# Optimization experiments

Measured on AMD Instinct MI355X. Metric: run time of the kernel, lower is better.

The kernel has to match this reference:

```python
"""One inference step (1 layer) of a hybrid decoder with parallel head groups (Hymba-style).

Per layer, over the residual stream x:
  h   = RMSNorm(x)
  [q|k|v|z|xBC|dt] = h @ w_in   (one combined input projection; columns partitioned among head groups)
  attention group : QK-norm, sliding-window (128) GQA with learned per-head sinks and a shared T5
                    relative-position bias (32 causal log buckets), in banded 128-query blocks
  SSD group       : causal depthwise conv(4)+SiLU on x/B/C, Mamba-2 SSD chunked scan (8 B/C groups),
                    D skip, SiLU(z) output gate with gated RMSNorm
  x   = x + concat(attn, ssd) @ w_out
  x   = x + ConvFFN(RMSNorm(x)):  (SiLU(causal_dwconv3(h W_gate)) * h W_up) W_down

Inputs:
  x_prompt (BATCH, SEQ, D_MODEL)          positions 0..SEQ-1
  x_sample (DEC_BATCH, DEC_SEQ, D_MODEL)  positions PAST_LEN..PAST_LEN+DEC_SEQ-1
  state_attn_k, state_attn_v (DEPTH, DEC_BATCH, WINDOW, KV_HEADS, HEAD_DIM)  last WINDOW k/v rows
  state_ssm      (DEPTH, DEC_BATCH, SSD_HEADS, SSD_HEAD_DIM, SSD_STATE)     SSD recurrent state
  state_ssd_conv (DEPTH, DEC_BATCH, SSD_CONV-1, CONV_DIM)                   last raw x/B/C rows
  state_ffn_conv (DEPTH, DEC_BATCH, FFN_CONV-1, D_FF)                       last gate-branch rows
  then weights (per-layer arrays carry a leading DEPTH axis; rel_bias is shared by all layers).

Returns the tuple
  (y_prompt (BATCH,SEQ,D_MODEL), y_sample (DEC_BATCH,DEC_SEQ,D_MODEL),
   p_attn_k, p_attn_v (DEPTH,BATCH,WINDOW,KV_HEADS,HEAD_DIM), p_ssm (DEPTH,BATCH,SSD_HEADS,SSD_HEAD_DIM,SSD_STATE),
   p_ssd_conv (DEPTH,BATCH,SSD_CONV-1,CONV_DIM), p_ffn_conv (DEPTH,BATCH,FFN_CONV-1,D_FF),
   s_attn_k, s_attn_v, s_ssm, s_ssd_conv, s_ffn_conv  (same layouts with DEC_BATCH))
"""
import math
import jax, jax.numpy as jnp
from jax import lax
import numpy as np

D_MODEL = 4096
BATCH = 4
SEQ = 2048
DEPTH = 1
DEC_BATCH = 128
DEC_SEQ = 8
PAST_LEN = 8192

HEAD_DIM = 128
ATTN_HEADS = D_MODEL // (2 * HEAD_DIM)
KV_HEADS = ATTN_HEADS // 4
Q_PER_KV = ATTN_HEADS // KV_HEADS
ATTN_WIDTH = ATTN_HEADS * HEAD_DIM
WINDOW = 128
BLOCK = 128
N_BUCKETS = 32
MAX_DISTANCE = 128
SSD_HEAD_DIM = 64
SSD_HEADS = D_MODEL // (2 * SSD_HEAD_DIM)
SSD_WIDTH = SSD_HEADS * SSD_HEAD_DIM
SSD_GROUPS = 8
HEADS_PER_GROUP = SSD_HEADS // SSD_GROUPS
SSD_STATE = 128
SSD_CONV = 4
SSD_CHUNK = 128
CONV_DIM = SSD_WIDTH + 2 * SSD_GROUPS * SSD_STATE
MIX_WIDTH = ATTN_WIDTH + SSD_WIDTH
IN_DIM = ATTN_WIDTH + 2 * KV_HEADS * HEAD_DIM + SSD_WIDTH + CONV_DIM + SSD_HEADS
D_FF = (8 * D_MODEL // 3 + 255) // 256 * 256
FFN_CONV = 3
EPS = 1e-6


def _rms(x, w):
    xf = x.astype(jnp.float32)
    y = xf * lax.rsqrt(jnp.mean(xf * xf, axis=-1, keepdims=True) + EPS)
    return (y * w.astype(jnp.float32)).astype(x.dtype)


def _causal_dwconv(x, prev, w, b):
    """x (B,L,C), prev (B,K-1,C) rows preceding x, w (K,C), b (C). Returns y (B,L,C), last K-1 rows."""
    K = w.shape[0]
    L = x.shape[1]
    xp = jnp.concatenate([prev.astype(x.dtype), x], axis=1)
    y = b + w[0] * xp[:, 0:L]
    for t in range(1, K):
        y = y + w[t] * xp[:, t:t + L]
    return y, xp[:, L:]


def _t5_bucket(dist):
    """Causal T5 bucketing of dist = query_pos - key_pos (int32)."""
    n = jnp.maximum(dist, 0)
    max_exact = N_BUCKETS // 2
    nf = jnp.maximum(n, 1).astype(jnp.float32)
    large = max_exact + (jnp.log(nf / max_exact) / math.log(MAX_DISTANCE / max_exact)
                         * (N_BUCKETS - max_exact)).astype(jnp.int32)
    large = jnp.minimum(large, N_BUCKETS - 1)
    return jnp.where(n < max_exact, n, large)


def _attend(q, k, v, dist, valid, sinks, rel_bias):
    """q (B,N,Lq,KV,G,Dh); k,v (B,N,Lk,KV,Dh); dist (1,Lq,Lk); valid (N|1,Lq,Lk)."""
    n, lq, lk = dist.shape
    bias = rel_bias.astype(jnp.float32)[_t5_bucket(dist)].reshape(n, lq, lk, KV_HEADS, Q_PER_KV)
    bias = jnp.transpose(bias, (0, 3, 4, 1, 2))
    s = jnp.einsum("bnqhgd,bnshd->bnhgqs", q, k, preferred_element_type=jnp.float32)
    s = s * (HEAD_DIM ** -0.5) + bias[None]
    s = jnp.where(valid[None, :, None, None], s, -jnp.inf)
    sink = sinks.astype(jnp.float32).reshape(1, 1, KV_HEADS, Q_PER_KV, 1, 1)
    m = jnp.maximum(jnp.max(s, axis=-1, keepdims=True), sink)
    p = jnp.exp(s - m)
    probs = p / (jnp.sum(p, axis=-1, keepdims=True) + jnp.exp(sink - m))
    return jnp.einsum("bnhgqs,bnshd->bnqhgd", probs.astype(v.dtype), v)


def _attn_prompt(q, k, v, sinks, rel_bias):
    """Banded blocks: each 128-query block reads its own and the previous key block."""
    b, L = q.shape[:2]
    nb = L // BLOCK
    qb = q.reshape(b, nb, BLOCK, KV_HEADS, Q_PER_KV, HEAD_DIM)

    def band(t):
        cur = t.reshape(b, nb, BLOCK, KV_HEADS, HEAD_DIM)
        prev = jnp.concatenate([jnp.zeros_like(cur[:, :1]), cur[:, :-1]], axis=1)
        return jnp.concatenate([prev, cur], axis=2)

    i = jnp.arange(BLOCK)[:, None]
    j = jnp.arange(2 * BLOCK)[None, :]
    dist = (i + BLOCK - j)[None]
    kpos = jnp.arange(nb)[:, None, None] * BLOCK - BLOCK + j[None]
    valid = (dist >= 0) & (dist < WINDOW) & (kpos >= 0)
    o = _attend(qb, band(k), band(v), dist, valid, sinks, rel_bias)
    return o.reshape(b, L, ATTN_WIDTH)


def _attn_sample(q, k, v, win_k, win_v, sinks, rel_bias):
    """New tokens read the WINDOW-row buffer (positions PAST_LEN-WINDOW..) plus themselves."""
    b, L = q.shape[:2]
    keys = jnp.concatenate([win_k.astype(k.dtype), k], axis=1)
    vals = jnp.concatenate([win_v.astype(v.dtype), v], axis=1)
    i = jnp.arange(L)[:, None]
    j = jnp.arange(WINDOW + L)[None, :]
    dist = (i + WINDOW - j)[None]
    kpos = PAST_LEN - WINDOW + j
    valid = (dist >= 0) & (dist < WINDOW) & (kpos[None] >= 0)
    o = _attend(q.reshape(b, 1, L, KV_HEADS, Q_PER_KV, HEAD_DIM), keys[:, None], vals[:, None],
                dist, valid, sinks, rel_bias)
    return o.reshape(b, L, ATTN_WIDTH), keys[:, -WINDOW:], vals[:, -WINDOW:]


def _ssd(x, dt, A, Bm, Cm, h0):
    """Mamba-2 SSD, chunked (exact per-token recurrence).
    x (b,L,H,P), dt (b,L,H), A (H) negative, Bm/Cm (b,L,G,N), h0 (b,H,P,N); all float32."""
    b, L = x.shape[:2]
    Q = SSD_CHUNK if L % SSD_CHUNK == 0 else L
    nc = L // Q
    G, Hg, P, N = SSD_GROUPS, HEADS_PER_GROUP, SSD_HEAD_DIM, SSD_STATE
    xc = x.reshape(b, nc, Q, G, Hg, P)
    dtc = dt.reshape(b, nc, Q, G, Hg)
    Bc = Bm.reshape(b, nc, Q, G, N)
    Cc = Cm.reshape(b, nc, Q, G, N)
    acs = jnp.cumsum(dtc * A.reshape(G, Hg), axis=2)
    xdt = xc * dtc[..., None]
    at = jnp.moveaxis(acs, 2, -1)
    seg = at[..., :, None] - at[..., None, :]
    causal = jnp.tril(jnp.ones((Q, Q), dtype=bool))
    Lmat = jnp.exp(jnp.where(causal, seg, -jnp.inf))
    cb = jnp.einsum("bclgn,bcsgn->bcgls", Cc, Bc)
    y_diag = jnp.einsum("bcgls,bcghls,bcsghp->bclghp", cb, Lmat, xdt)
    decay_end = jnp.exp(acs[:, :, -1:] - acs)
    st = jnp.einsum("bclgn,bclgh,bclghp->bcghpn", Bc, decay_end, xdt)
    chunk_decay = jnp.exp(acs[:, :, -1])

    def step(h, inp):
        s_c, d_c = inp
        return d_c[..., None, None] * h + s_c, h

    hT, h_in = lax.scan(step, h0.reshape(b, G, Hg, P, N),
                        (jnp.moveaxis(st, 1, 0), jnp.moveaxis(chunk_decay, 1, 0)))
    h_in = jnp.moveaxis(h_in, 0, 1)
    y_off = jnp.einsum("bclgn,bcghpn,bclgh->bclghp", Cc, h_in, jnp.exp(acs))
    y = (y_diag + y_off).reshape(b, L, SSD_HEADS, P)
    return y, hT.reshape(b, SSD_HEADS, P, N)


def _layer(x, win_k, win_v, ssm_h, ssd_prev, ffn_prev, rel_bias,
           mix_norm_w, w_in, q_norm_w, k_norm_w, attn_sinks, ssd_conv_w, ssd_conv_b,
           ssd_dt_bias, ssd_A_log, ssd_D, ssd_norm_w, w_out,
           ffn_norm_w, w_gate, w_up, ffn_conv_w, ffn_conv_b, w_down):
    b, L, _ = x.shape
    h = _rms(x, mix_norm_w)
    proj = h @ w_in
    offs = np.cumsum([ATTN_WIDTH, KV_HEADS * HEAD_DIM, KV_HEADS * HEAD_DIM, SSD_WIDTH, CONV_DIM])
    q, k, v, z, xbc, dt = jnp.split(proj, [int(o) for o in offs], axis=-1)

    q = _rms(q.reshape(b, L, ATTN_HEADS, HEAD_DIM), q_norm_w)
    k = _rms(k.reshape(b, L, KV_HEADS, HEAD_DIM), k_norm_w)
    v = v.reshape(b, L, KV_HEADS, HEAD_DIM)
    if win_k is None:
        attn = _attn_prompt(q, k, v, attn_sinks, rel_bias)
        new_k, new_v = k[:, -WINDOW:], v[:, -WINDOW:]
    else:
        attn, new_k, new_v = _attn_sample(q, k, v, win_k, win_v, attn_sinks, rel_bias)

    xbc_c, new_conv = _causal_dwconv(xbc, ssd_prev, ssd_conv_w, ssd_conv_b)
    xbc_c = jax.nn.silu(xbc_c).astype(jnp.float32)
    xs, Bm, Cm = jnp.split(xbc_c, [SSD_WIDTH, SSD_WIDTH + SSD_GROUPS * SSD_STATE], axis=-1)
    xs = xs.reshape(b, L, SSD_HEADS, SSD_HEAD_DIM)
    dtv = jax.nn.softplus(dt.astype(jnp.float32) + ssd_dt_bias.astype(jnp.float32))
    A = -jnp.exp(ssd_A_log.astype(jnp.float32))
    y, hT = _ssd(xs, dtv, A, Bm.reshape(b, L, SSD_GROUPS, SSD_STATE),
                 Cm.reshape(b, L, SSD_GROUPS, SSD_STATE), ssm_h.astype(jnp.float32))
    y = (y + ssd_D.astype(jnp.float32)[:, None] * xs).reshape(b, L, SSD_WIDTH)
    y = _rms(y * jax.nn.silu(z.astype(jnp.float32)), ssd_norm_w).astype(x.dtype)

    x = x + jnp.concatenate([attn.astype(x.dtype), y], axis=-1) @ w_out

    h2 = _rms(x, ffn_norm_w)
    g = h2 @ w_gate
    u = h2 @ w_up
    gc, new_ffn = _causal_dwconv(g, ffn_prev, ffn_conv_w, ffn_conv_b)
    x = x + (jax.nn.silu(gc) * u) @ w_down
    return x, new_k, new_v, hT.astype(x.dtype), new_conv, new_ffn


def setup_inputs(seed: int = 0) -> dict:
    key = jax.random.key(seed)
    ks = jax.random.split(key, 32)
    f32 = jnp.float32
    nrm = lambda k, shape, s=1.0: (jax.random.normal(k, shape, f32) * s)
    dt0 = jnp.exp(jax.random.uniform(ks[20], (DEPTH, SSD_HEADS), f32) * (math.log(0.1) - math.log(0.001))
                  + math.log(0.001))
    return {
        "x_prompt": nrm(ks[0], (BATCH, SEQ, D_MODEL)),
        "x_sample": nrm(ks[1], (DEC_BATCH, DEC_SEQ, D_MODEL)),
        "state_attn_k": nrm(ks[2], (DEPTH, DEC_BATCH, WINDOW, KV_HEADS, HEAD_DIM)),
        "state_attn_v": nrm(ks[3], (DEPTH, DEC_BATCH, WINDOW, KV_HEADS, HEAD_DIM)),
        "state_ssm": nrm(ks[4], (DEPTH, DEC_BATCH, SSD_HEADS, SSD_HEAD_DIM, SSD_STATE), 0.5),
        "state_ssd_conv": nrm(ks[5], (DEPTH, DEC_BATCH, SSD_CONV - 1, CONV_DIM)),
        "state_ffn_conv": nrm(ks[6], (DEPTH, DEC_BATCH, FFN_CONV - 1, D_FF)),
        "rel_bias": nrm(ks[7], (N_BUCKETS, ATTN_HEADS), 0.5),
        "mix_norm_w": 1.0 + nrm(ks[8], (DEPTH, D_MODEL), 0.02),
        "w_in": nrm(ks[9], (DEPTH, D_MODEL, IN_DIM), D_MODEL ** -0.5),
        "q_norm_w": 1.0 + nrm(ks[10], (DEPTH, HEAD_DIM), 0.02),
        "k_norm_w": 1.0 + nrm(ks[11], (DEPTH, HEAD_DIM), 0.02),
        "attn_sinks": nrm(ks[12], (DEPTH, ATTN_HEADS), 0.5),
        "ssd_conv_w": nrm(ks[13], (DEPTH, SSD_CONV, CONV_DIM), SSD_CONV ** -0.5),
        "ssd_conv_b": nrm(ks[14], (DEPTH, CONV_DIM), 0.01),
        "ssd_dt_bias": dt0 + jnp.log(-jnp.expm1(-dt0)),
        "ssd_A_log": jnp.log(jax.random.uniform(ks[15], (DEPTH, SSD_HEADS), f32, 1.0, 16.0)),
        "ssd_D": 1.0 + nrm(ks[16], (DEPTH, SSD_HEADS), 0.1),
        "ssd_norm_w": 1.0 + nrm(ks[17], (DEPTH, SSD_WIDTH), 0.02),
        "w_out": nrm(ks[18], (DEPTH, MIX_WIDTH, D_MODEL), MIX_WIDTH ** -0.5),
        "ffn_norm_w": 1.0 + nrm(ks[19], (DEPTH, D_MODEL), 0.02),
        "w_gate": nrm(ks[21], (DEPTH, D_MODEL, D_FF), D_MODEL ** -0.5),
        "w_up": nrm(ks[22], (DEPTH, D_MODEL, D_FF), D_MODEL ** -0.5),
        "ffn_conv_w": nrm(ks[23], (DEPTH, FFN_CONV, D_FF), FFN_CONV ** -0.5),
        "ffn_conv_b": nrm(ks[24], (DEPTH, D_FF), 0.01),
        "w_down": nrm(ks[25], (DEPTH, D_FF, D_MODEL), D_FF ** -0.5),
    }


def reference(x_prompt, x_sample, state_attn_k, state_attn_v, state_ssm, state_ssd_conv, state_ffn_conv,
              rel_bias, mix_norm_w, w_in, q_norm_w, k_norm_w, attn_sinks, ssd_conv_w, ssd_conv_b,
              ssd_dt_bias, ssd_A_log, ssd_D, ssd_norm_w, w_out, ffn_norm_w, w_gate, w_up,
              ffn_conv_w, ffn_conv_b, w_down):
    yp, ys = x_prompt, x_sample
    bp = x_prompt.shape[0]
    outs_p, outs_s = [], []
    for l in range(DEPTH):
        lw = (mix_norm_w[l], w_in[l], q_norm_w[l], k_norm_w[l], attn_sinks[l], ssd_conv_w[l], ssd_conv_b[l],
              ssd_dt_bias[l], ssd_A_log[l], ssd_D[l], ssd_norm_w[l], w_out[l],
              ffn_norm_w[l], w_gate[l], w_up[l], ffn_conv_w[l], ffn_conv_b[l], w_down[l])
        h0 = jnp.zeros((bp, SSD_HEADS, SSD_HEAD_DIM, SSD_STATE), jnp.float32)
        c0 = jnp.zeros((bp, SSD_CONV - 1, CONV_DIM), yp.dtype)
        f0 = jnp.zeros((bp, FFN_CONV - 1, D_FF), yp.dtype)
        yp, *sp = _layer(yp, None, None, h0, c0, f0, rel_bias, *lw)
        ys, *ss = _layer(ys, state_attn_k[l], state_attn_v[l], state_ssm[l], state_ssd_conv[l],
                         state_ffn_conv[l], rel_bias, *lw)
        outs_p.append(sp)
        outs_s.append(ss)
    p_k = jnp.stack([o[0] for o in outs_p])
    p_v = jnp.stack([o[1] for o in outs_p])
    p_ssm = jnp.stack([o[2] for o in outs_p])
    p_conv = jnp.stack([o[3] for o in outs_p])
    p_ffn = jnp.stack([o[4] for o in outs_p])
    s_k = jnp.stack([o[0] for o in outs_s])
    s_v = jnp.stack([o[1] for o in outs_s])
    s_ssm = jnp.stack([o[2] for o in outs_s])
    s_conv = jnp.stack([o[3] for o in outs_s])
    s_ffn = jnp.stack([o[4] for o in outs_s])
    return (yp, ys, p_k, p_v, p_ssm, p_conv, p_ffn, s_k, s_v, s_ssm, s_conv, s_ffn)
```

## Files before the change

### kernel.hip

```cpp
#include <hip/hip_runtime.h>
#include <cstdio>
#include <cstdint>
namespace pg8 {
#define PG8_LAS __attribute__((address_space(3)))
typedef unsigned short bf16_t;
typedef short bf16x8 __attribute__((ext_vector_type(8)));
typedef float f32x4 __attribute__((ext_vector_type(4)));
typedef unsigned u32x4 __attribute__((ext_vector_type(4)));
constexpr int BM = 256, BK = 64, HALF = 128, HTB = HALF * BK * 2  , STAGE_BYTES = 8 * HTB, NXCD = 8, WGM = 8;

__host__ __device__ __forceinline__ int lds_byte(int r, int c) { const int st = (r >> 4) * 2 + (c >> 5), rr = r & 15, cc = c & 31, ob = rr * 64 + cc * 2; return st * 1024 + (ob ^ (((ob >> 9) & 1) << 5)); }
__host__ __device__ __forceinline__ void stage_rc(int b, int& R, int& C) { const int st = b / 1024, sb = b % 1024, swz = sb ^ (((sb >> 9) & 1) << 5); R = (st >> 1) * 16 + swz / 64; C = (st & 1) * 32 + (swz % 64) / 2; }
__host__ __device__ __forceinline__ int perm32(int rho) { const int n = rho >> 4, i = rho & 15; return 8 * (i >> 2) + 4 * n + (i & 3); }

struct Unit { int pm, pn; };
struct Gemm { const bf16_t* A; const bf16_t* Bt; int M, N, K; };

struct StaticOrder {
    int nM, nN, nwg, G, c;
    __host__ __device__ void init(int M, int N, int G_, int c_) { nM = M / BM; nN = N / BM; nwg = nM * nN; G = G_; c = c_; }
    __host__ __device__ bool next(int i, Unit& u) const {
        const long L = (long)i * G + c; if (L >= nwg) return false;
        int wgid = (int)L; { const int q = nwg / NXCD, r = nwg % NXCD, xcd = wgid % NXCD, off = wgid / NXCD; wgid = (xcd < r ? xcd * (q + 1) : r * (q + 1) + (xcd - r) * q) + off; }
        const int nig = WGM * nN, gid = wgid / nig, fm = gid * WGM, gsz = (nM - fm) < WGM ? (nM - fm) : WGM;
        u.pm = fm + ((wgid % nig) % gsz); u.pn = (wgid % nig) / gsz; return true;
    }
    __device__ __forceinline__ void a_ready(const Unit&) const {}
    __device__ __forceinline__ void done(const Unit&) const {}
};

__device__ __forceinline__ unsigned cvt_pk_bf16(float lo, float hi) { unsigned r; asm volatile("v_cvt_pk_bf16_f32 %0, %1, %2" : "=v"(r) : "v"(lo), "v"(hi)); return r; }
typedef float f32x2 __attribute__((ext_vector_type(2)));

struct EpiStoreBf16 {
    static constexpr bool PERM = true, AFTER_DRAIN = false;
    bf16_t* O; int ldc;
    __device__ __forceinline__ void operator()(const f32x4 (&acc)[2][2][4][2], const Unit& u, int wr, int wc, int fr, int fq) const {
        const int row0 = u.pm * BM + wr * 64 + fr; const int col0 = u.pn * BM + wc * 32 + 8 * fq;
#pragma unroll
        for (int ai = 0; ai < 2; ++ai)
#pragma unroll
            for (int m = 0; m < 4; ++m) { bf16_t* rowp = O + (size_t)(row0 + ai * HALF + m * 16) * ldc + col0;
#pragma unroll
                for (int bj = 0; bj < 2; ++bj) { const f32x4 v0 = acc[ai][bj][m][0], v1 = acc[ai][bj][m][1];
                    u32x4 w; w.x = cvt_pk_bf16(v0[0], v0[1]); w.y = cvt_pk_bf16(v0[2], v0[3]); w.z = cvt_pk_bf16(v1[0], v1[1]); w.w = cvt_pk_bf16(v1[2], v1[3]);
                    *(u32x4*)(rowp + bj * HALF) = w; } }
    }
};
struct EpiResF32 {
    static constexpr bool PERM = false, AFTER_DRAIN = false;
    const float* base0; const float* base1; int split_row; float* out; int ldc;
    __device__ __forceinline__ void operator()(const f32x4 (&acc)[2][2][4][2], const Unit& u, int wr, int wc, int fr, int fq) const {
        const int row0 = u.pm * BM + wr * 64 + fr; const int col0 = u.pn * BM + wc * 32 + 4 * fq;
        const float* base = (u.pm * BM >= split_row) ? (base1 - (size_t)split_row * ldc) : base0;
#pragma unroll
        for (int ai = 0; ai < 2; ++ai)
#pragma unroll
            for (int m = 0; m < 4; ++m) { const size_t off = (size_t)(row0 + ai * HALF + m * 16) * ldc + col0;
#pragma unroll
                for (int bj = 0; bj < 2; ++bj)
#pragma unroll
                    for (int n = 0; n < 2; ++n) { const f32x4 b = *(const f32x4*)(base + off + bj * HALF + n * 16); *(f32x4*)(out + off + bj * HALF + n * 16) = b + acc[ai][bj][m][n]; }
                if (m & 1) asm volatile("" ::: "memory"); }
    }
};
template <class Epi, class Sched, bool ALIGN_EPI = false, bool SP2 = false>
__device__ __forceinline__ void gemm_phase(PG8_LAS unsigned char* lds, const Gemm g, const Sched& S, const Epi& E) {
    const int tid = threadIdx.x, wid = __builtin_amdgcn_readfirstlane(tid >> 6), lane = tid & 63, wr = wid >> 2, wc = wid & 3, fr = lane & 15, fq = lane >> 4;
    const int K = g.K, nt = K / BK;
    unsigned voffA[2], voffB[2];
#pragma unroll
    for (int i = 0; i < 2; ++i) { int R, C; stage_rc(tid * 16 + i * 8192, R, C); const int Rb = Epi::PERM ? ((R & ~31) + perm32(R & 31)) : R;
        voffA[i] = (unsigned)(R * K + C) * 2u; voffB[i] = (unsigned)(Rb * K + C) * 2u; }
    const size_t kstep = (size_t)(BK * 2);
    const size_t hstep = (size_t)HALF * K * 2;
    const size_t tstep = 2 * hstep;
    const unsigned ldsw = (unsigned)wid * 1024u;
    const int aoff = lds_byte(wr * 64 + fr, fq * 8), boff = lds_byte(wc * 32 + fr, fq * 8);
#define PG8_SA(b, h) (((b) * 2 + (h)) * HTB)
#define PG8_SB(b, h) ((4 + (b) * 2 + (h)) * HTB)
#define PG8_STAGE(bufoff, gbase, voff) do { _Pragma("unroll") for (int _i = 0; _i < 2; ++_i) \
        __builtin_amdgcn_global_load_lds((const unsigned*)((const char*)(gbase) + (voff)[_i]), (PG8_LAS unsigned*)(lds + (bufoff) + ldsw + _i * 8192), 16, 0, 0); } while (0)
#define PG8_LDA(dst, b, h) do { _Pragma("unroll") for (int m = 0; m < 4; ++m) _Pragma("unroll") for (int k = 0; k < 2; ++k) dst[m][k] = *(const PG8_LAS bf16x8*)(lds + PG8_SA(b, h) + aoff + m * 2048 + k * 1024); } while (0)
#define PG8_LDB(dst, b, h) do { _Pragma("unroll") for (int n = 0; n < 2; ++n) _Pragma("unroll") for (int k = 0; k < 2; ++k) dst[n][k] = *(const PG8_LAS bf16x8*)(lds + PG8_SB(b, h) + boff + n * 2048 + k * 1024); } while (0)
#define PG8_MMA(ai, bj, At, Bt) do { __builtin_amdgcn_s_setprio(1); _Pragma("unroll") for (int m = 0; m < 4; ++m) _Pragma("unroll") for (int n = 0; n < 2; ++n) _Pragma("unroll") for (int k = 0; k < 2; ++k) \
        acc[ai][bj][m][n] = __builtin_amdgcn_mfma_f32_16x16x32_bf16(Bt[n][k], At[m][k], acc[ai][bj][m][n], 0, 0, 0); __builtin_amdgcn_s_setprio(0); } while (0)
#define PG8_WAIT_V(n) asm volatile("s_waitcnt vmcnt(" #n ")" ::: "memory")
#define PG8_WAIT_L(n) asm volatile("s_waitcnt lgkmcnt(" #n ")" ::: "memory")
#define PG8_BAR __builtin_amdgcn_s_barrier()
#define PG8_SCHED __builtin_amdgcn_sched_barrier(0)
    Unit cur, nxt; int ui = 0;
    if (!S.next(0, cur)) return;
    f32x4 acc[2][2][4][2];
#pragma unroll
    for (int a = 0; a < 2; ++a)
#pragma unroll
        for (int b = 0; b < 2; ++b)
#pragma unroll
            for (int m = 0; m < 4; ++m)
#pragma unroll
                for (int n = 0; n < 2; ++n) acc[a][b][m][n] = (f32x4){0.f, 0.f, 0.f, 0.f};
    bf16x8 At[4][2], B0[2][2], B1[2][2];
    const char* cA = (const char*)g.A + (size_t)cur.pm * tstep; const char* cB = (const char*)g.Bt + (size_t)cur.pn * tstep;
    S.a_ready(cur);
    if constexpr (SP2) {
        PG8_STAGE(PG8_SB(0, 0), cB, voffB); PG8_STAGE(PG8_SB(0, 1), cB + hstep, voffB); PG8_STAGE(PG8_SA(0, 0), cA, voffA); PG8_STAGE(PG8_SA(0, 1), cA + hstep, voffA);
        if (wr == 1) PG8_BAR;
        PG8_WAIT_V(2); PG8_BAR;
        PG8_STAGE(PG8_SB(1, 0), cB + kstep, voffB); PG8_STAGE(PG8_SA(1, 0), cA + kstep, voffA); PG8_STAGE(PG8_SB(1, 1), cB + hstep + kstep, voffB);
        PG8_WAIT_V(6); PG8_BAR;
    } else {
        PG8_STAGE(PG8_SB(0, 0), cB, voffB); PG8_STAGE(PG8_SA(0, 0), cA, voffA); PG8_STAGE(PG8_SB(0, 1), cB + hstep, voffB); PG8_STAGE(PG8_SA(0, 1), cA + hstep, voffA);
        if (wr == 1) PG8_BAR;
        PG8_WAIT_V(4); PG8_BAR;
        PG8_STAGE(PG8_SB(1, 0), cB + kstep, voffB); PG8_STAGE(PG8_SA(1, 0), cA + kstep, voffA); PG8_STAGE(PG8_SB(1, 1), cB + hstep + kstep, voffB);
        PG8_WAIT_V(6); PG8_BAR;
    }
    for (;;) {
        const bool has_next = S.next(ui + 1, nxt);
        const char* nA = has_next ? (const char*)g.A + (size_t)nxt.pm * tstep : cA; const char* nB = has_next ? (const char*)g.Bt + (size_t)nxt.pn * tstep : cB;
        for (int t = 0; t < nt; t += 2) {
            const bool last = (t == nt - 2);
            const char* a1 = cA + (size_t)(t + 1) * kstep;
            const char* a2 = last ? nA : cA + (size_t)(t + 2) * kstep; const char* b2 = last ? nB : cB + (size_t)(t + 2) * kstep;
            const char* a3 = a2 + kstep; const char* b3 = b2 + kstep;
            if (last && has_next) S.a_ready(nxt);
            if constexpr (SP2) {
            PG8_LDB(B0, 0, 0); PG8_LDB(B1, 0, 1); PG8_SCHED; PG8_LDA(At, 0, 0); PG8_STAGE(PG8_SA(1, 1), a1 + hstep, voffA);
            PG8_WAIT_V(8); PG8_WAIT_L(0); PG8_BAR; PG8_MMA(0, 0, At, B0); PG8_MMA(0, 1, At, B1); PG8_BAR; PG8_SCHED;
            PG8_LDA(At, 0, 1); PG8_STAGE(PG8_SB(0, 0), b2, voffB); PG8_STAGE(PG8_SB(0, 1), b2 + hstep, voffB); PG8_STAGE(PG8_SA(0, 0), a2, voffA);
            PG8_WAIT_V(8); PG8_WAIT_L(0); PG8_BAR; PG8_MMA(1, 0, At, B0); PG8_MMA(1, 1, At, B1); PG8_BAR; PG8_SCHED;
            PG8_LDB(B0, 1, 0); PG8_LDB(B1, 1, 1); PG8_SCHED; PG8_LDA(At, 1, 0); PG8_STAGE(PG8_SA(0, 1), a2 + hstep, voffA);
            PG8_WAIT_V(8); PG8_WAIT_L(0); PG8_BAR; PG8_MMA(0, 0, At, B0); PG8_MMA(0, 1, At, B1); PG8_BAR; PG8_SCHED;
            PG8_LDA(At, 1, 1); PG8_STAGE(PG8_SB(1, 0), b3, voffB); PG8_STAGE(PG8_SB(1, 1), b3 + hstep, voffB); PG8_STAGE(PG8_SA(1, 0), a3, voffA);
            PG8_WAIT_V(8); PG8_WAIT_L(0); PG8_BAR; PG8_MMA(1, 0, At, B0); PG8_MMA(1, 1, At, B1); PG8_BAR; PG8_SCHED;
            } else {
            PG8_LDB(B0, 0, 0); PG8_SCHED; PG8_LDA(At, 0, 0); PG8_STAGE(PG8_SA(1, 1), a1 + hstep, voffA);
            PG8_WAIT_L(8); PG8_BAR; PG8_WAIT_L(0); PG8_MMA(0, 0, At, B0); PG8_BAR; PG8_SCHED;
            PG8_LDB(B1, 0, 1); PG8_STAGE(PG8_SB(0, 0), b2, voffB);
            PG8_BAR; PG8_WAIT_L(0); PG8_MMA(0, 1, At, B1); PG8_BAR;
            PG8_LDA(At, 0, 1); PG8_STAGE(PG8_SA(0, 0), a2, voffA);
            PG8_BAR; PG8_WAIT_L(0); PG8_MMA(1, 0, At, B0); PG8_BAR; PG8_SCHED;
            PG8_STAGE(PG8_SB(0, 1), b2 + hstep, voffB);
            PG8_WAIT_V(6); PG8_BAR; PG8_MMA(1, 1, At, B1); PG8_BAR;
            PG8_LDB(B0, 1, 0); PG8_SCHED; PG8_LDA(At, 1, 0); PG8_STAGE(PG8_SA(0, 1), a2 + hstep, voffA);
            PG8_WAIT_L(8); PG8_BAR; PG8_WAIT_L(0); PG8_MMA(0, 0, At, B0); PG8_BAR; PG8_SCHED;
            PG8_LDB(B1, 1, 1); PG8_STAGE(PG8_SB(1, 0), b3, voffB);
            PG8_BAR; PG8_WAIT_L(0); PG8_MMA(0, 1, At, B1); PG8_BAR;
            PG8_LDA(At, 1, 1); PG8_STAGE(PG8_SA(1, 0), a3, voffA);
            PG8_BAR; PG8_WAIT_L(0); PG8_MMA(1, 0, At, B0); PG8_BAR; PG8_SCHED;
            PG8_STAGE(PG8_SB(1, 1), b3 + hstep, voffB);
            PG8_WAIT_V(6); PG8_BAR; PG8_MMA(1, 1, At, B1); PG8_BAR;
            }
        }
        if constexpr (ALIGN_EPI) { if (wr == 0) PG8_BAR; }
        if constexpr (!Epi::AFTER_DRAIN) { E(acc, cur, wr, wc, fr, fq); S.done(cur); }
        if (!has_next) break;
#pragma unroll
        for (int a = 0; a < 2; ++a)
#pragma unroll
            for (int b = 0; b < 2; ++b)
#pragma unroll
                for (int m = 0; m < 4; ++m)
#pragma unroll
                    for (int n = 0; n < 2; ++n) acc[a][b][m][n] = (f32x4){0.f, 0.f, 0.f, 0.f};
        cur = nxt; cA = nA; cB = nB; ++ui;
        if constexpr (ALIGN_EPI) { if (wr == 1) PG8_BAR; }
    }
    PG8_WAIT_V(0);
    if constexpr (!ALIGN_EPI) { if (wr == 0) PG8_BAR; }
    PG8_BAR;
    if constexpr (Epi::AFTER_DRAIN) { E.fused(acc, cur, wr, wc, fr, fq, lds, wid, lane); S.done(cur); }
#undef PG8_SA
#undef PG8_SB
#undef PG8_STAGE
#undef PG8_LDA
#undef PG8_LDB
#undef PG8_MMA
#undef PG8_WAIT_V
#undef PG8_WAIT_L
#undef PG8_BAR
#undef PG8_SCHED
}
}
#ifndef PG8_SP2
#define PG8_SP2 true
#endif
#ifndef PG8_ALIGN
#define PG8_ALIGN true
#endif
#ifndef MK_N_LAUNCHES
#define MK_N_LAUNCHES 1
#endif
constexpr int N_LAUNCHES = MK_N_LAUNCHES;
constexpr int N_PHASES = 9;
constexpr int NWAVES = 8;

constexpr int DM = 4096, SEQ = 2048, NBP = 4, MP = NBP * SEQ, NBS = 128, LS = 8, MS = NBS * LS, M = MP + MS;
constexpr int C_Q = 0, C_K = 2048, C_V = 2560, C_Z = 3072, C_X = 5120, C_DT = 9216, LDP = 9472;
constexpr int DFF = 11008, NGU = 2 * DFF;
constexpr float EPS = 1e-6f, LOG2E = 1.4426950408889634f;

constexpr size_t O_YP = 0, O_YS = 33554432, O_PK = 37748736, O_PV = 38010880, O_PSSM = 38273024, O_PCONV = 39321600, O_PFFN = 39370752,
                 O_SK = 39458816, O_SV = 47847424, O_SSSM = 56236032, O_SCONV = 89790464, O_SFFN = 91363328, O_END = 94181376;

constexpr size_t MiB = 1u << 20;
constexpr size_t WS_CTL = 0, CTL_ZERO_BYTES = 1 * MiB;
constexpr size_t WS_W3 = 2 * MiB;
constexpr size_t WS_W4 = 174 * MiB;
constexpr size_t WS_XN = 260 * MiB;
constexpr size_t WS_W1 = 332 * MiB;
constexpr size_t WS_W2 = 406 * MiB;
constexpr size_t WS_PROJ = 438 * MiB;
constexpr size_t WS_MIX = 605 * MiB;
constexpr size_t WS_GU = 332 * MiB;
constexpr size_t WS_ACT = 719 * MiB;
constexpr size_t WS_END = 913 * MiB;
static_assert(WS_W3 + (size_t)NGU * DM * 2 <= WS_W4 && WS_W4 + (size_t)DM * DFF * 2 <= WS_XN && WS_XN + (size_t)M * DM * 2 <= WS_W1 && WS_W1 + (size_t)LDP * DM * 2 <= WS_W2 &&
              WS_W2 + (size_t)DM * DM * 2 <= WS_PROJ && WS_PROJ + (size_t)M * LDP * 2 <= WS_MIX && WS_MIX + (size_t)M * DM * 2 <= WS_ACT && WS_GU + (size_t)M * NGU * 2 <= WS_ACT &&
              WS_ACT + (size_t)M * DFF * 2 <= WS_END, "d_ws map");

constexpr int CW_TMO = 0, CW_CODE = 1, CW_BAR = 4096, CW_Q = 8192  , CW_SSQ = 16384  ;

constexpr int RING_OFF = 0, RING_BYTES = 131072;
constexpr int TB_OFF = 131072;
constexpr int CWL_OFF = TB_OFF + 8192;
constexpr int LDSCTL_OFF = CWL_OFF + 6400, MISC_OFF = LDSCTL_OFF + 320;
constexpr int LDS_BYTES = 147456;
static_assert(MISC_OFF + 128 <= LDS_BYTES && (MISC_OFF % 16) == 0, "LDS map");

#define GAS __attribute__((address_space(1)))
#define LAS __attribute__((address_space(3)))
typedef unsigned short bf16;
typedef unsigned u32x4 __attribute__((ext_vector_type(4)));
typedef unsigned u32x2 __attribute__((ext_vector_type(2)));
typedef float f32x4 __attribute__((ext_vector_type(4)));
typedef float f32x16 __attribute__((ext_vector_type(16)));
typedef short bf16x8 __attribute__((ext_vector_type(8)));
typedef short s16x4 __attribute__((ext_vector_type(4)));
typedef short v4i16_t __attribute__((ext_vector_type(4)));
typedef GAS unsigned gu32;
#define RLX_AGENT __ATOMIC_RELAXED, __HIP_MEMORY_SCOPE_AGENT
#define LDS_WAIT() asm volatile("s_waitcnt lgkmcnt(0)" ::: "memory")
#define VM_WAIT() asm volatile("s_waitcnt vmcnt(0)" ::: "memory")
#define MFMA32(a, b, c) __builtin_amdgcn_mfma_f32_32x32x16_bf16((a), (b), (c), 0, 0, 0)
typedef float f32x2_t __attribute__((ext_vector_type(2)));
typedef __bf16 bf16x2_t __attribute__((ext_vector_type(2)));
__device__ __forceinline__ unsigned cvtpk(float lo, float hi) { f32x2_t v = {lo, hi}; bf16x2_t b = __builtin_convertvector(v, bf16x2_t); return __builtin_bit_cast(unsigned, b); }
__device__ __forceinline__ float bf2f(unsigned short h) { return __uint_as_float((unsigned)h << 16); }
__device__ __forceinline__ float bflo(unsigned w) { return __uint_as_float(w << 16); }
__device__ __forceinline__ float bfhi(unsigned w) { return __uint_as_float(w & 0xffff0000u); }
__device__ __forceinline__ void unpack8(const u32x4 w, float (&f)[8]) { f[0] = bflo(w.x); f[1] = bfhi(w.x); f[2] = bflo(w.y); f[3] = bfhi(w.y); f[4] = bflo(w.z); f[5] = bfhi(w.z); f[6] = bflo(w.w); f[7] = bfhi(w.w); }
__device__ __forceinline__ u32x4 pack8(const float (&f)[8]) { u32x4 w; w.x = cvtpk(f[0], f[1]); w.y = cvtpk(f[2], f[3]); w.z = cvtpk(f[4], f[5]); w.w = cvtpk(f[6], f[7]); return w; }
__device__ __forceinline__ float silu_f(float x) { return x * __builtin_amdgcn_rcpf(1.0f + __expf(-x)); }
__device__ __forceinline__ float softplus_f(float x) { return x > 20.f ? x : log1pf(__expf(x)); }
__device__ __forceinline__ int crow(int r, int hi) { return (r & 3) + 8 * (r >> 2) + 4 * hi; }
__device__ __forceinline__ s16x4 vtr(const LAS unsigned char* p) { return __builtin_bit_cast(s16x4, __builtin_amdgcn_ds_read_tr16_b64_v4i16((LAS v4i16_t*)p)); }
__device__ __forceinline__ bf16x8 cat4(s16x4 a, s16x4 b) { bf16x8 r; r[0] = a[0]; r[1] = a[1]; r[2] = a[2]; r[3] = a[3]; r[4] = b[0]; r[5] = b[1]; r[6] = b[2]; r[7] = b[3]; return r; }
__device__ __forceinline__ bf16x8 pack_step(const f32x16& x, int s) {
    u32x4 p; p.x = cvtpk(x[8 * s], x[8 * s + 1]); p.y = cvtpk(x[8 * s + 2], x[8 * s + 3]); p.z = cvtpk(x[8 * s + 4], x[8 * s + 5]); p.w = cvtpk(x[8 * s + 6], x[8 * s + 7]);
    return __builtin_bit_cast(bf16x8, p);
}
__device__ __forceinline__ float wave_sum(float v) {
#pragma unroll
    for (int o = 1; o < 64; o <<= 1) v += __shfl_xor(v, o);
    return v;
}

struct Args { const float* in[26]; float* out; unsigned char* ws; int ph_lo, ph_hi, grid, pad; };
#define KARG ((const __attribute__((address_space(4))) Args*)__builtin_amdgcn_kernarg_segment_ptr())
#define P_x_prompt (KARG->in[0])
#define P_x_sample (KARG->in[1])
#define P_st_k (KARG->in[2])
#define P_st_v (KARG->in[3])
#define P_st_ssm (KARG->in[4])
#define P_st_conv (KARG->in[5])
#define P_st_ffn (KARG->in[6])
#define P_rel_bias (KARG->in[7])
#define P_mix_nw (KARG->in[8])
#define P_w_in (KARG->in[9])
#define P_q_nw (KARG->in[10])
#define P_k_nw (KARG->in[11])
#define P_sinks (KARG->in[12])
#define P_conv_w (KARG->in[13])
#define P_conv_b (KARG->in[14])
#define P_dt_bias (KARG->in[15])
#define P_A_log (KARG->in[16])
#define P_Dv (KARG->in[17])
#define P_ssd_nw (KARG->in[18])
#define P_w_out (KARG->in[19])
#define P_ffn_nw (KARG->in[20])
#define P_w_gate (KARG->in[21])
#define P_w_up (KARG->in[22])
#define P_fconv_w (KARG->in[23])
#define P_fconv_b (KARG->in[24])
#define P_w_down (KARG->in[25])
#define P_out (KARG->out)
#define P_ws (KARG->ws)
#define P_W1 ((bf16*)(P_ws + WS_W1))
#define P_W2 ((bf16*)(P_ws + WS_W2))
#define P_W3 ((bf16*)(P_ws + WS_W3))
#define P_W4 ((bf16*)(P_ws + WS_W4))
#define P_XN ((bf16*)(P_ws + WS_XN))
#define P_PROJ ((bf16*)(P_ws + WS_PROJ))
#define P_MIX ((bf16*)(P_ws + WS_MIX))
#define P_GU ((bf16*)(P_ws + WS_GU))
#define P_ACT ((bf16*)(P_ws + WS_ACT))
#define P_ctl ((gu32*)(P_ws + WS_CTL))
#define P_ssq ((float*)(P_ws + WS_CTL) + CW_SSQ)
struct Ptrs {};
#define XB_TMO      128
#define XB_XCNT(j)  (256  + 64 * (j))
#define XB_XSUB(j)  (1280 + 64 * (j))
#define XB_XGEN(j)  (2304 + 64 * (j))
#define XB_TOP      3328
#define XB_TOPGEN   3392
#define XCD_BAR_WORDS 3456
#define XB_SPIN_CAP (1u << 18)

__device__ __forceinline__ unsigned xb_ld(unsigned* p)              { return __hip_atomic_load(p, __ATOMIC_RELAXED, __HIP_MEMORY_SCOPE_AGENT); }
__device__ __forceinline__ unsigned xb_add(unsigned* p, unsigned v) { return __hip_atomic_fetch_add(p, v, __ATOMIC_RELAXED, __HIP_MEMORY_SCOPE_AGENT); }
__device__ __forceinline__ unsigned xb_xcc_id() { return (unsigned)__builtin_amdgcn_s_getreg((3 << 11) | 20) & 0xFu; }
#define XB_SPIN(cond, bar) do { unsigned _sp = 0; while (cond) { __builtin_amdgcn_s_sleep(1); \
    if ((++_sp & 255u) == 0u) { if (xb_ld(&(bar)[XB_TMO])) break; if (_sp > XB_SPIN_CAP) { atomicAdd(&(bar)[XB_TMO], 1u); break; } } } } while (0)

struct XcdBarrier {
    unsigned* bar; unsigned x;
    volatile LAS unsigned* st;
};

__device__ __forceinline__ XcdBarrier xcd_barrier_post(unsigned* bar, volatile LAS unsigned* st) {
    XcdBarrier b; b.bar = bar; b.x = xb_xcc_id(); b.st = st;
    if (threadIdx.x == 0) (void)xb_add(&bar[XB_XCNT(b.x)], 1u);
    return b;
}
__device__ __forceinline__ void xcd_barrier_complete(unsigned* bar, unsigned x, unsigned& nloc, unsigned& nx) {
    const unsigned G = (unsigned)KARG->grid;
    unsigned sum, cnt, mine, sp = 0u;
    for (;;) {
        sum = 0u; cnt = 0u; mine = 0u;
#pragma unroll
        for (unsigned j = 0; j < 16; ++j) { const unsigned c = xb_ld(&bar[XB_XCNT(j)]); sum += c; cnt += (c > 0u) ? 1u : 0u; mine = (j == x) ? c : mine; }
        if (sum == G) break;
        __builtin_amdgcn_s_sleep(1);
        if ((++sp & 255u) == 0u) { if (xb_ld(&bar[XB_TMO])) break; if (sp > XB_SPIN_CAP) { atomicAdd(&bar[XB_TMO], 1u); break; } }
    }
    nloc = mine > 0u ? mine : 1u; nx = cnt > 0u ? cnt : 1u;
}

__device__ __forceinline__ void xcd_barrier(const XcdBarrier& b) {
    asm volatile("s_waitcnt vmcnt(0)" ::: "memory");
    __syncthreads();
    if (threadIdx.x == 0) {
        unsigned* bar = b.bar;
        __builtin_amdgcn_s_waitcnt(0);
        unsigned nloc = b.st[0], nx = b.st[1];
        if (nloc == 0u) { xcd_barrier_complete(bar, b.x, nloc, nx); b.st[0] = nloc; b.st[1] = nx; }
        const unsigned old = xb_add(&bar[XB_XSUB(b.x)], 1u);
        const unsigned gen = old / nloc;
        if (old + 1u == (gen + 1u) * nloc) {
            __builtin_amdgcn_fence(__ATOMIC_RELEASE, "agent");
            asm volatile("s_waitcnt vmcnt(0)" ::: "memory");
            const unsigned og = xb_add(&bar[XB_TOP], 1u);
            const unsigned tg = og / nx;
            if (og + 1u == (tg + 1u) * nx) xb_add(&bar[XB_TOPGEN], 1u);
            else XB_SPIN(xb_ld(&bar[XB_TOPGEN]) == tg, bar);
            __builtin_amdgcn_fence(__ATOMIC_ACQUIRE, "agent");
            xb_add(&bar[XB_XGEN(b.x)], 1u);
            asm volatile("s_waitcnt vmcnt(0)" ::: "memory");
        } else {
            XB_SPIN(xb_ld(&bar[XB_XGEN(b.x)]) == gen, bar);
            __builtin_amdgcn_fence(__ATOMIC_ACQUIRE, "agent");
            asm volatile("s_waitcnt vmcnt(0)" ::: "memory");
        }
    }
    __syncthreads();
}


struct Frame { LAS unsigned char* lds; int tid, lane, wave, G, bid; };

__device__ __forceinline__ int wq_next(gu32* ctr, volatile LAS unsigned* slot, int tid) {
    __syncthreads();
    if (tid == 0) *slot = __hip_atomic_fetch_add(ctr, 1u, RLX_AGENT);
    __syncthreads();
    return (int)*slot;
}

__device__ __forceinline__ void p0_transpose_item(const float* W, int K, int N, bf16* WT, int mode, LAS float* scr, int item, int lane) {
    const int nblk = N / 32, kb = item / nblk, nb = item % nblk, k0 = 64 * kb, n0 = 32 * nb;
    const int rb = (mode == 0) ? n0 : ((n0 >> 7) * 256 + (n0 & 127) + (mode == 2 ? 128 : 0));
#pragma unroll 8
    for (int i = 0; i < 32; ++i) { const int kk = 2 * i + (lane >> 5); scr[kk * 33 + (lane & 31)] = W[(size_t)(k0 + kk) * N + n0 + (lane & 31)]; }
    LDS_WAIT(); asm volatile("" ::: "memory");
    const int c = lane & 7;
#pragma unroll
    for (int j = 0; j < 4; ++j) { const int n = (lane >> 3) + 8 * j; const LAS float* s = scr + (8 * c) * 33 + n;
        u32x4 o; o.x = cvtpk(s[0 * 33], s[1 * 33]); o.y = cvtpk(s[2 * 33], s[3 * 33]); o.z = cvtpk(s[4 * 33], s[5 * 33]); o.w = cvtpk(s[6 * 33], s[7 * 33]);
        *(u32x4*)(WT + (size_t)(rb + n) * K + k0 + 8 * c) = o; }
    LDS_WAIT(); asm volatile("" ::: "memory");
}
__device__ __forceinline__ void rms_row_to_bf16(const float* xrow, const float* w, bf16* orow, int lane) {
    const f32x4* xr = (const f32x4*)xrow + lane; f32x4 v[16]; float s = 0.f;
#pragma unroll
    for (int j = 0; j < 16; ++j) { v[j] = xr[64 * j]; s += (v[j].x * v[j].x + v[j].y * v[j].y) + (v[j].z * v[j].z + v[j].w * v[j].w); }
    const float rstd = 1.0f / sqrtf(wave_sum(s) * (1.0f / DM) + EPS);
    const f32x4* wr = (const f32x4*)w + lane; u32x2* o8 = (u32x2*)orow + lane;
#pragma unroll
    for (int j = 0; j < 16; ++j) { const f32x4 wv = wr[64 * j]; u32x2 o; o.x = cvtpk(v[j].x * rstd * wv.x, v[j].y * rstd * wv.y); o.y = cvtpk(v[j].z * rstd * wv.z, v[j].w * rstd * wv.w); o8[64 * j] = o; }
}
__device__ __forceinline__ void p0_prologue(const Frame& F, const Ptrs& P) {
    LAS float* scr = (LAS float*)(F.lds + RING_OFF + F.wave * 16384);
    const int gw = F.bid * NWAVES + F.wave, NGW = F.G * NWAVES;
    constexpr int I_1 = (DM / 64) * (9248 / 32), I_2 = (DM / 64) * (DM / 32), I_3 = (DM / 64) * (DFF / 32), I_4 = (DFF / 64) * (DM / 32);
    constexpr int NITEMS = I_1 + I_2 + 2 * I_3 + I_4;
    for (int it = gw; it < NITEMS; it += NGW) {
        int r = it;
        if (r < I_1) { p0_transpose_item(P_w_in, DM, 9248, P_W1, 0, scr, r, F.lane); continue; } r -= I_1;
        if (r < I_2) { p0_transpose_item(P_w_out, DM, DM, P_W2, 0, scr, r, F.lane); continue; } r -= I_2;
        if (r < I_3) { p0_transpose_item(P_w_gate, DM, DFF, P_W3, 1, scr, r, F.lane); continue; } r -= I_3;
        if (r < I_3) { p0_transpose_item(P_w_up, DM, DFF, P_W3, 2, scr, r, F.lane); continue; } r -= I_3;
        p0_transpose_item(P_w_down, DFF, DM, P_W4, 0, scr, r, F.lane);
    }
    for (int m = gw; m < M; m += NGW) { const float* xr = (m < MP) ? P_x_prompt + (size_t)m * DM : P_x_sample + (size_t)(m - MP) * DM; rms_row_to_bf16(xr, P_mix_nw, P_XN + (size_t)m * DM, F.lane); }
}

constexpr int KS = 272, VS = 320;
__device__ __forceinline__ int t5_bucket(int n) { if (n < 16) return n; const float v = logf((float)n / 16.0f) / 2.0794415f * 16.0f; const int l = 16 + (int)v; return l < 31 ? l : 31; }

__device__ __forceinline__ void attn_task(const LAS unsigned char* Kl, const LAS unsigned char* Vl, int kt0, const bf16x8 (&qf)[8], int d0, int jmin, const LAS float* tb, float sink2, bf16* outp, int lane) {
    const int q = lane & 31, hi = lane >> 5;
    asm volatile("" : "+v"(d0));
    f32x16 st[5];
#pragma unroll
    for (int t = 0; t < 5; ++t) {
        f32x16 a; for (int i = 0; i < 16; ++i) a[i] = 0.f;
        const LAS unsigned char* kp = Kl + ((kt0 + t) * 32 + q) * KS + hi * 16;
#pragma unroll
        for (int ks = 0; ks < 8; ++ks) a = MFMA32(*(const LAS bf16x8*)(kp + ks * 32), qf[ks], a);
        st[t] = a; __builtin_amdgcn_sched_barrier(0);
    }
    float mx = sink2;
#pragma unroll
    for (int t = 0; t < 5; ++t)
#pragma unroll
        for (int r = 0; r < 16; ++r) { const int jj = 32 * t + crow(r, hi); const int dist = d0 - jj; const bool ok = ((unsigned)dist < 128u) && (jj >= jmin);
            float bv = tb[dist & 127]; asm volatile("" : "+v"(bv)); const float s = ok ? st[t][r] + bv : -__builtin_inff(); st[t][r] = s; mx = fmaxf(mx, s); }
    mx = fmaxf(mx, __shfl_xor(mx, 32));
    float l = 0.f;
#pragma unroll
    for (int t = 0; t < 5; ++t)
#pragma unroll
        for (int r = 0; r < 16; ++r) { const float p = __builtin_amdgcn_exp2f(st[t][r] - mx); st[t][r] = p; l += p; }
    l += __shfl_xor(l, 32); l += __builtin_amdgcn_exp2f(sink2 - mx);
    const float inv = 1.0f / l;
    f32x16 ot[4];
#pragma unroll
    for (int d = 0; d < 4; ++d) for (int i = 0; i < 16; ++i) ot[d][i] = 0.f;
    const int g4 = lane >> 4, i16 = lane & 15;
    const LAS unsigned char* vp = Vl + (kt0 * 32 + 4 * hi + (i16 >> 2)) * VS + ((g4 & 1) * 16 + (i16 & 3) * 4) * 2;
#pragma unroll
    for (int t = 0; t < 5; ++t)
#pragma unroll
        for (int s2 = 0; s2 < 2; ++s2) { const bf16x8 pf = pack_step(st[t], s2);
#pragma unroll
            for (int d = 0; d < 4; ++d) { const LAS unsigned char* a = vp + (t * 32 + s2 * 16) * VS + d * 64; const bf16x8 vf = cat4(vtr(a), vtr(a + 8 * VS)); ot[d] = MFMA32(vf, pf, ot[d]); } __builtin_amdgcn_sched_barrier(0); }
#pragma unroll
    for (int d = 0; d < 4; ++d)
#pragma unroll
        for (int r4 = 0; r4 < 4; ++r4) { u32x2 w; w.x = cvtpk(ot[d][4 * r4] * inv, ot[d][4 * r4 + 1] * inv); w.y = cvtpk(ot[d][4 * r4 + 2] * inv, ot[d][4 * r4 + 3] * inv);
            *(u32x2*)(outp + 32 * d + 8 * r4 + 4 * hi) = w; }
}
__device__ __forceinline__ void load_q(const bf16* qp, const float* qnw, int hi, bf16x8 (&qf)[8]) {
    u32x4 qw[8]; float ss = 0.f;
#pragma unroll
    for (int ks = 0; ks < 8; ++ks) { qw[ks] = *(const u32x4*)(qp + 16 * ks); float f[8]; unpack8(qw[ks], f);
#pragma unroll
        for (int i = 0; i < 8; ++i) ss += f[i] * f[i]; }
    ss += __shfl_xor(ss, 32);
    const float sc = (1.0f / sqrtf(ss * (1.0f / 128.0f) + EPS)) * 0.08838834764831845f * LOG2E;
#pragma unroll
    for (int ks = 0; ks < 8; ++ks) { float f[8]; unpack8(qw[ks], f); const f32x4 w0 = *(const f32x4*)(qnw + 16 * ks + 8 * hi), w1 = *(const f32x4*)(qnw + 16 * ks + 8 * hi + 4);
        f[0] *= sc * w0.x; f[1] *= sc * w0.y; f[2] *= sc * w0.z; f[3] *= sc * w0.w; f[4] *= sc * w1.x; f[5] *= sc * w1.y; f[6] *= sc * w1.z; f[7] *= sc * w1.w;
        qf[ks] = __builtin_bit_cast(bf16x8, pack8(f)); }
}
__device__ __forceinline__ float red16(float v) { v += __shfl_xor(v, 1); v += __shfl_xor(v, 2); v += __shfl_xor(v, 4); v += __shfl_xor(v, 8); return v; }

__device__ __forceinline__ void attn_prompt_unit(const Frame& F, const Ptrs& P, int unit) {
    const int kvh = unit & 3, qb = (unit >> 2) & 31, b = unit >> 7, t0 = 64 * qb, rowb = b * SEQ;
    LAS unsigned char* Kl = F.lds + RING_OFF; LAS unsigned char* Vl = Kl + 192 * KS;
    for (int task = F.tid; task < 192 * 16; task += 512) {
        const int r = task >> 4, ch = task & 15, pos = t0 - 128 + r;
        u32x4 kw = (u32x4){0u, 0u, 0u, 0u}, vw = kw;
        if (pos >= 0) { const bf16* pr = P_PROJ + (size_t)(rowb + pos) * LDP + kvh * 128 + ch * 8; kw = *(const u32x4*)(pr + C_K); vw = *(const u32x4*)(pr + C_V); }
        float kf[8]; unpack8(kw, kf); float ss = 0.f;
#pragma unroll
        for (int i = 0; i < 8; ++i) ss += kf[i] * kf[i];
        ss = red16(ss);
        const float rstd = 1.0f / sqrtf(ss * (1.0f / 128.0f) + EPS);
        const f32x4 w0 = *(const f32x4*)(P_k_nw + ch * 8), w1 = *(const f32x4*)(P_k_nw + ch * 8 + 4);
        kf[0] *= rstd * w0.x; kf[1] *= rstd * w0.y; kf[2] *= rstd * w0.z; kf[3] *= rstd * w0.w; kf[4] *= rstd * w1.x; kf[5] *= rstd * w1.y; kf[6] *= rstd * w1.z; kf[7] *= rstd * w1.w;
        *(LAS u32x4*)(Kl + r * KS + ch * 16) = pack8(kf);
        *(LAS u32x4*)(Vl + r * VS + ch * 16) = vw;
        if (t0 >= SEQ - 128 && r >= 128) {
            const size_t o = (((size_t)b * 128 + (pos - (SEQ - 128))) * 4 + kvh) * 128 + ch * 8; float vf[8]; unpack8(vw, vf);
            *(f32x4*)(P_out + O_PK + o) = (f32x4){kf[0], kf[1], kf[2], kf[3]}; *(f32x4*)(P_out + O_PK + o + 4) = (f32x4){kf[4], kf[5], kf[6], kf[7]};
            *(f32x4*)(P_out + O_PV + o) = (f32x4){vf[0], vf[1], vf[2], vf[3]}; *(f32x4*)(P_out + O_PV + o + 4) = (f32x4){vf[4], vf[5], vf[6], vf[7]};
        }
    }
    __builtin_amdgcn_sched_barrier(0);
    const int q = F.lane & 31, hi = F.lane >> 5, g = F.wave >> 1, sub = F.wave & 1, head = kvh * 4 + g;
    const int row = rowb + t0 + 32 * sub + q;
    bf16x8 qf[8]; load_q(P_PROJ + (size_t)row * LDP + C_Q + head * 128 + 8 * hi, P_q_nw, hi, qf);
    __syncthreads();
    attn_task(Kl, Vl, sub, qf, 128 + q, 128 - t0 - 32 * sub, (const LAS float*)(F.lds + TB_OFF) + head * 128, P_sinks[head] * LOG2E, P_MIX + (size_t)row * DM + head * 128, F.lane);
}
__device__ __forceinline__ void attn_sample_unit(const Frame& F, const Ptrs& P, int unit) {
    const int kvh = unit & 3, b = unit >> 2;
    LAS unsigned char* Kl = F.lds + RING_OFF; LAS unsigned char* Vl = Kl + 160 * KS;
    for (int task = F.tid; task < 160 * 16; task += 512) {
        const int r = task >> 4, ch = task & 15;
        float kf[8], vf[8];
#pragma unroll
        for (int i = 0; i < 8; ++i) { kf[i] = 0.f; vf[i] = 0.f; }
        if (r < 128) {
            const size_t o = (((size_t)b * 128 + r) * 4 + kvh) * 128 + ch * 8;
            const f32x4 a0 = *(const f32x4*)(P_st_k + o), a1 = *(const f32x4*)(P_st_k + o + 4), c0 = *(const f32x4*)(P_st_v + o), c1 = *(const f32x4*)(P_st_v + o + 4);
            kf[0] = a0.x; kf[1] = a0.y; kf[2] = a0.z; kf[3] = a0.w; kf[4] = a1.x; kf[5] = a1.y; kf[6] = a1.z; kf[7] = a1.w;
            vf[0] = c0.x; vf[1] = c0.y; vf[2] = c0.z; vf[3] = c0.w; vf[4] = c1.x; vf[5] = c1.y; vf[6] = c1.z; vf[7] = c1.w;
            if (r >= 8) { const size_t o2 = o - (size_t)8 * 4 * 128; *(f32x4*)(P_out + O_SK + o2) = a0; *(f32x4*)(P_out + O_SK + o2 + 4) = a1; *(f32x4*)(P_out + O_SV + o2) = c0; *(f32x4*)(P_out + O_SV + o2 + 4) = c1; }
        } else if (r < 136) {
            const bf16* pr = P_PROJ + (size_t)(MP + b * 8 + (r - 128)) * LDP + kvh * 128 + ch * 8;
            unpack8(*(const u32x4*)(pr + C_K), kf); unpack8(*(const u32x4*)(pr + C_V), vf);
        }
        float ss = 0.f;
#pragma unroll
        for (int i = 0; i < 8; ++i) ss += kf[i] * kf[i];
        ss = red16(ss);
        if (r >= 128 && r < 136) {
            const float rstd = 1.0f / sqrtf(ss * (1.0f / 128.0f) + EPS);
            const f32x4 w0 = *(const f32x4*)(P_k_nw + ch * 8), w1 = *(const f32x4*)(P_k_nw + ch * 8 + 4);
            kf[0] *= rstd * w0.x; kf[1] *= rstd * w0.y; kf[2] *= rstd * w0.z; kf[3] *= rstd * w0.w; kf[4] *= rstd * w1.x; kf[5] *= rstd * w1.y; kf[6] *= rstd * w1.z; kf[7] *= rstd * w1.w;
            const size_t o2 = (((size_t)b * 128 + 120 + (r - 128)) * 4 + kvh) * 128 + ch * 8;
            *(f32x4*)(P_out + O_SK + o2) = (f32x4){kf[0], kf[1], kf[2], kf[3]}; *(f32x4*)(P_out + O_SK + o2 + 4) = (f32x4){kf[4], kf[5], kf[6], kf[7]};
            *(f32x4*)(P_out + O_SV + o2) = (f32x4){vf[0], vf[1], vf[2], vf[3]}; *(f32x4*)(P_out + O_SV + o2 + 4) = (f32x4){vf[4], vf[5], vf[6], vf[7]};
        }
        *(LAS u32x4*)(Kl + r * KS + ch * 16) = pack8(kf);
        *(LAS u32x4*)(Vl + r * VS + ch * 16) = pack8(vf);
    }
    __syncthreads();
    if (F.wave == 0) {
        const int q = F.lane & 31, hi = F.lane >> 5, g = q >> 3, i = q & 7, head = kvh * 4 + g, row = MP + b * 8 + i;
        bf16x8 qf[8]; load_q(P_PROJ + (size_t)row * LDP + C_Q + head * 128 + 8 * hi, P_q_nw, hi, qf);
        attn_task(Kl, Vl, 0, qf, 128 + i, 0, (const LAS float*)(F.lds + TB_OFF) + head * 128, P_sinks[head] * LOG2E, P_MIX + (size_t)row * DM + head * 128, F.lane);
    }
}

constexpr int XSTR = 144, BSTR = 272;
constexpr int L_XS = 0, L_XW = 18432, L_BS = 36864, L_CS = 71680, L_HS = 106496, L_ACS = 123904, L_DTV = 124416;
__device__ __forceinline__ void conv4_8(const bf16* src, int pos, const LAS float* cw, float (&o)[8], u32x4& center) {
    float acc[8];
#pragma unroll
    for (int i = 0; i < 8; ++i) acc[i] = cw[4 * 320 + i];
#pragma unroll
    for (int k = 0; k < 4; ++k) { u32x4 w = (u32x4){0u, 0u, 0u, 0u}; if (pos - 3 + k >= 0) w = *(const u32x4*)(src + (long)(k - 3) * LDP); if (k == 3) center = w;
        float f[8]; unpack8(w, f);
#pragma unroll
        for (int i = 0; i < 8; ++i) acc[i] += cw[k * 320 + i] * f[i]; }
#pragma unroll
    for (int i = 0; i < 8; ++i) o[i] = silu_f(acc[i]);
}
__device__ __forceinline__ void store8f(float* p, const u32x4 w) { float f[8]; unpack8(w, f); *(f32x4*)p = (f32x4){f[0], f[1], f[2], f[3]}; *(f32x4*)(p + 4) = (f32x4){f[4], f[5], f[6], f[7]}; }

__device__ __forceinline__ void ssd_prompt_unit(const Frame& F, const Ptrs& P, int unit) {
    const int h = unit & 31, b = unit >> 5, grp = h >> 2, rowb0 = b * SEQ;
    LAS unsigned char* L = F.lds + RING_OFF;
    LAS float* CWL = (LAS float*)(F.lds + CWL_OFF); LAS float* ACS = (LAS float*)(L + L_ACS); LAS float* DTV = (LAS float*)(L + L_DTV);
    for (int i = F.tid; i < 5 * 320; i += 512) { const int k = i / 320, ci = i % 320; const int ch = ci < 64 ? h * 64 + ci : (ci < 192 ? 2048 + grp * 128 + (ci - 64) : 3072 + grp * 128 + (ci - 192));
        CWL[i] = k < 4 ? P_conv_w[k * 4096 + ch] : P_conv_b[ch]; }
    for (int i = F.tid; i < 64 * BSTR / 4; i += 512) ((LAS unsigned*)(L + L_HS))[i] = 0u;
    f32x16 hacc; for (int i = 0; i < 16; ++i) hacc[i] = 0.f;
    const float Ah = -__expf(P_A_log[h]), Dh = P_Dv[h], dtb = P_dt_bias[h];
    const int q = F.lane & 31, hi = F.lane >> 5, g4 = F.lane >> 4, i16 = F.lane & 15;
    for (int c = 0; c < 16; ++c) {
        __syncthreads();
        const int rowb = rowb0 + 128 * c;
        if (F.wave == 0) {
            const int ta = 2 * F.lane;
            const float dv0 = softplus_f(bf2f(P_PROJ[(size_t)(rowb + ta) * LDP + C_DT + h]) + dtb), dv1 = softplus_f(bf2f(P_PROJ[(size_t)(rowb + ta + 1) * LDP + C_DT + h]) + dtb);
            const float a0 = dv0 * Ah, a1 = dv1 * Ah; float s = a0 + a1;
#pragma unroll
            for (int off = 1; off < 64; off <<= 1) { const float t = __shfl_up(s, off); if (F.lane >= off) s += t; }
            ACS[ta] = s - a1; ACS[ta + 1] = s; DTV[ta] = dv0; DTV[ta + 1] = dv1;
        }
        for (int task = F.tid; task < 1024; task += 512) { const int l = task >> 3, cc = task & 7; float o[8]; u32x4 ctr;
            conv4_8(P_PROJ + (size_t)(rowb + l) * LDP + C_X + h * 64 + cc * 8, 128 * c + l, CWL + cc * 8, o, ctr);
            *(LAS u32x4*)(L + L_XS + l * XSTR + cc * 16) = pack8(o);
            if (c == 15 && l >= 125) store8f(P_out + O_PCONV + ((size_t)b * 3 + (l - 125)) * 4096 + h * 64 + cc * 8, ctr); }
        for (int task = F.tid; task < 2048; task += 512) { const int l = task >> 4, cc = task & 15; float o[8]; u32x4 ctr;
            conv4_8(P_PROJ + (size_t)(rowb + l) * LDP + C_X + 2048 + grp * 128 + cc * 8, 128 * c + l, CWL + 64 + cc * 8, o, ctr);
            *(LAS u32x4*)(L + L_BS + l * BSTR + cc * 16) = pack8(o);
            if (c == 15 && l >= 125 && (h & 3) == 0) store8f(P_out + O_PCONV + ((size_t)b * 3 + (l - 125)) * 4096 + 2048 + grp * 128 + cc * 8, ctr); }
        for (int task = F.tid; task < 2048; task += 512) { const int l = task >> 4, cc = task & 15; float o[8]; u32x4 ctr;
            conv4_8(P_PROJ + (size_t)(rowb + l) * LDP + C_X + 3072 + grp * 128 + cc * 8, 128 * c + l, CWL + 192 + cc * 8, o, ctr);
            *(LAS u32x4*)(L + L_CS + l * BSTR + cc * 16) = pack8(o);
            if (c == 15 && l >= 125 && (h & 3) == 0) store8f(P_out + O_PCONV + ((size_t)b * 3 + (l - 125)) * 4096 + 3072 + grp * 128 + cc * 8, ctr); }
        __syncthreads();
        const float acs_end = ACS[127];
        for (int task = F.tid; task < 1024; task += 512) { const int l = task >> 3, cc = task & 7; float f[8]; unpack8(*(const LAS u32x4*)(L + L_XS + l * XSTR + cc * 16), f);
            const float sc = DTV[l] * __expf(acs_end - ACS[l]);
#pragma unroll
            for (int i = 0; i < 8; ++i) f[i] *= sc;
            *(LAS u32x4*)(L + L_XW + l * XSTR + cc * 16) = pack8(f); }
        __syncthreads();
        {
            const int pt = F.wave & 1, lt = F.wave >> 1, l = 32 * lt + q;
            bf16x8 cf[8];
#pragma unroll
            for (int ks = 0; ks < 8; ++ks) cf[ks] = *(const LAS bf16x8*)(L + L_CS + l * BSTR + ks * 32 + hi * 16);
            f32x16 y; for (int i = 0; i < 16; ++i) y[i] = 0.f;
            if (c > 0) {
#pragma unroll
                for (int ks = 0; ks < 8; ++ks) y = MFMA32(*(const LAS bf16x8*)(L + L_HS + (32 * pt + q) * BSTR + ks * 32 + hi * 16), cf[ks], y);
            }
            const float acs_l = ACS[l], ea = __expf(acs_l);
#pragma unroll
            for (int i = 0; i < 16; ++i) y[i] *= ea;
            for (int st = 0; st <= lt; ++st) {
                f32x16 g; for (int i = 0; i < 16; ++i) g[i] = 0.f;
#pragma unroll
                for (int ks = 0; ks < 8; ++ks) g = MFMA32(*(const LAS bf16x8*)(L + L_BS + (32 * st + q) * BSTR + ks * 32 + hi * 16), cf[ks], g);
#pragma unroll
                for (int r = 0; r < 16; ++r) { const int s = 32 * st + crow(r, hi); g[r] = (s <= l) ? g[r] * __expf(acs_l - ACS[s]) * DTV[s] : 0.f; }
#pragma unroll
                for (int s2 = 0; s2 < 2; ++s2) { const bf16x8 pf = pack_step(g, s2);
                    const LAS unsigned char* a = L + L_XS + (32 * st + 16 * s2 + 4 * hi + (i16 >> 2)) * XSTR + (32 * pt + (g4 & 1) * 16 + (i16 & 3) * 4) * 2;
                    y = MFMA32(cat4(vtr(a), vtr(a + 8 * XSTR)), pf, y); }
            }
            const int row = rowb + l; const bf16* zp = P_PROJ + (size_t)row * LDP + C_Z + h * 64 + 32 * pt + 4 * hi; float ssq = 0.f;
#pragma unroll
            for (int r4 = 0; r4 < 4; ++r4) { const u32x2 zw = *(const u32x2*)(zp + 8 * r4); const u32x2 xw = *(const LAS u32x2*)(L + L_XS + l * XSTR + (32 * pt + 8 * r4 + 4 * hi) * 2);
                const f32x4 nw = *(const f32x4*)(P_ssd_nw + h * 64 + 32 * pt + 8 * r4 + 4 * hi);
                const float z0 = bflo(zw.x), z1 = bfhi(zw.x), z2 = bflo(zw.y), z3 = bfhi(zw.y);
                const float g0 = (y[4 * r4] + Dh * bflo(xw.x)) * silu_f(z0), g1 = (y[4 * r4 + 1] + Dh * bfhi(xw.x)) * silu_f(z1), g2 = (y[4 * r4 + 2] + Dh * bflo(xw.y)) * silu_f(z2), g3 = (y[4 * r4 + 3] + Dh * bfhi(xw.y)) * silu_f(z3);
                ssq += (g0 * g0 + g1 * g1) + (g2 * g2 + g3 * g3);
                u32x2 w; w.x = cvtpk(g0 * nw.x, g1 * nw.y); w.y = cvtpk(g2 * nw.z, g3 * nw.w);
                *(u32x2*)(P_MIX + (size_t)row * DM + 2048 + h * 64 + 32 * pt + 8 * r4 + 4 * hi) = w; }
            ssq += __shfl_xor(ssq, 32);
            if (hi == 0) atomicAdd(P_ssq + row, ssq);
        }
        __syncthreads();
        {
            const int pt = F.wave & 1, nt = F.wave >> 1; const float eend = __expf(acs_end);
#pragma unroll
            for (int i = 0; i < 16; ++i) hacc[i] *= eend;
#pragma unroll
            for (int ks = 0; ks < 8; ++ks) { const int srow = 16 * ks + 8 * hi + (i16 >> 2), cofs = ((g4 & 1) * 16 + (i16 & 3) * 4) * 2;
                const LAS unsigned char* a = L + L_XW + srow * XSTR + 64 * pt + cofs; const LAS unsigned char* bp = L + L_BS + srow * BSTR + 64 * nt + cofs;
                hacc = MFMA32(cat4(vtr(a), vtr(a + 4 * XSTR)), cat4(vtr(bp), vtr(bp + 4 * BSTR)), hacc); }
#pragma unroll
            for (int r = 0; r < 16; ++r) *(LAS unsigned short*)(L + L_HS + (32 * pt + crow(r, hi)) * BSTR + (32 * nt + q) * 2) = (unsigned short)(cvtpk(hacc[r], 0.f) & 0xffffu);
        }
    }
    {   const int pt = F.wave & 1, nt = F.wave >> 1;
#pragma unroll
        for (int r = 0; r < 16; ++r) P_out[O_PSSM + ((size_t)(b * 32 + h) * 64 + 32 * pt + crow(r, hi)) * 128 + 32 * nt + q] = hacc[r]; }
}

__device__ __forceinline__ void ssd_sample_unit(const Frame& F, const Ptrs& P, int unit) {
    const int grp = unit & 7, b = unit >> 3;
    LAS float* XC = (LAS float*)(F.lds + RING_OFF); LAS float* BC = XC + 2048; LAS float* CC = BC + 1024; LAS float* DTVs = CC + 1024; LAS float* DAs = DTVs + 32; LAS float* ZC = DAs + 32;
    {   const int ci = F.tid; int ch, stride; LAS float* dst;
        if (ci < 256) { ch = grp * 256 + ci; dst = XC + ci; stride = 256; } else if (ci < 384) { ch = 2048 + grp * 128 + (ci - 256); dst = BC + (ci - 256); stride = 128; } else { ch = 3072 + grp * 128 + (ci - 384); dst = CC + (ci - 384); stride = 128; }
        float xp[11];
#pragma unroll
        for (int j = 0; j < 3; ++j) xp[j] = P_st_conv[((size_t)b * 3 + j) * 4096 + ch];
#pragma unroll
        for (int t = 0; t < 8; ++t) xp[3 + t] = bf2f(P_PROJ[(size_t)(MP + b * 8 + t) * LDP + C_X + ch]);
        const float w0 = P_conv_w[ch], w1 = P_conv_w[4096 + ch], w2 = P_conv_w[8192 + ch], w3 = P_conv_w[12288 + ch], bb = P_conv_b[ch];
#pragma unroll
        for (int t = 0; t < 8; ++t) dst[t * stride] = silu_f(bb + w0 * xp[t] + w1 * xp[t + 1] + w2 * xp[t + 2] + w3 * xp[t + 3]);
#pragma unroll
        for (int j = 0; j < 3; ++j) P_out[O_SCONV + ((size_t)b * 3 + j) * 4096 + ch] = xp[8 + j];
        if (ci < 256) {
#pragma unroll
            for (int t = 0; t < 8; ++t) ZC[t * 256 + ci] = bf2f(P_PROJ[(size_t)(MP + b * 8 + t) * LDP + C_Z + grp * 256 + ci]); }
    }
    if (F.tid < 32) { const int hh = F.tid >> 3, t = F.tid & 7, h = grp * 4 + hh;
        const float dv = softplus_f(bf2f(P_PROJ[(size_t)(MP + b * 8 + t) * LDP + C_DT + h]) + P_dt_bias[h]); DTVs[F.tid] = dv; DAs[F.tid] = __expf(-dv * __expf(P_A_log[h])); }
    __syncthreads();
    const int hh = F.wave >> 1, half = F.wave & 1, h = grp * 4 + hh, n4 = F.lane & 31, prow = F.lane >> 5;
    const size_t sofs = ((size_t)(b * 32 + h) * 64 + 32 * half + prow) * 128 + 4 * n4;
    f32x4 hreg[16];
#pragma unroll
    for (int i = 0; i < 16; ++i) hreg[i] = *(const f32x4*)(P_st_ssm + sofs + (size_t)(2 * i) * 128);
    const float Dh = P_Dv[h]; const bool valid = n4 < 16; const int p = 32 * half + 2 * (n4 & 15) + prow; const float nw = P_ssd_nw[h * 64 + p];
#pragma unroll 1
    for (int t = 0; t < 8; ++t) {
        const float da = DAs[hh * 8 + t], dv = DTVs[hh * 8 + t]; const f32x4 B4 = *(const LAS f32x4*)(BC + t * 128 + 4 * n4), C4 = *(const LAS f32x4*)(CC + t * 128 + 4 * n4);
        float yt = 0.f;
#pragma unroll
        for (int i = 0; i < 16; ++i) { const float xv = XC[t * 256 + hh * 64 + 32 * half + 2 * i + prow] * dv; hreg[i] = hreg[i] * da + xv * B4;
            float part = (hreg[i].x * C4.x + hreg[i].y * C4.y) + (hreg[i].z * C4.z + hreg[i].w * C4.w);
            part += __shfl_xor(part, 1); part += __shfl_xor(part, 2); part += __shfl_xor(part, 4); part += __shfl_xor(part, 8); part += __shfl_xor(part, 16);
            if (n4 == i) yt = part; }
        const int row = MP + b * 8 + t;
        const float x = XC[t * 256 + hh * 64 + p], z = ZC[t * 256 + hh * 64 + p]; const float yg = (yt + Dh * x) * silu_f(z);
        const float ss = wave_sum(valid ? yg * yg : 0.f);
        if (F.lane == 0) atomicAdd(P_ssq + row, ss);
        if (valid) P_MIX[(size_t)row * DM + 2048 + h * 64 + p] = (bf16)(cvtpk(yg * nw, 0.f) & 0xffffu);
    }
#pragma unroll
    for (int i = 0; i < 16; ++i) *(f32x4*)(P_out + O_SSSM + sofs + (size_t)(2 * i) * 128) = hreg[i];
}

__device__ __forceinline__ void p2_mixer(const Frame& F, const Ptrs& P, volatile LAS unsigned* slot) {
    {
        LAS float* TB = (LAS float*)(F.lds + TB_OFF);
        for (int i = F.tid; i < 16 * 128; i += 512) { const int hd = i >> 7, dist = i & 127; TB[i] = P_rel_bias[t5_bucket(dist) * 16 + hd] * LOG2E; }
    }
#ifndef MIX_MASK
#define MIX_MASK 15
#endif
    if (MIX_MASK & 1) for (;;) { const int u = wq_next(P_ctl + CW_Q + 0 * 64, slot, F.tid); if (u >= 128) break; ssd_prompt_unit(F, P, u); }
    if (MIX_MASK & 2) for (;;) { const int u = wq_next(P_ctl + CW_Q + 1 * 64, slot, F.tid); if (u >= 512) break; attn_prompt_unit(F, P, u); }
    if (MIX_MASK & 4) for (;;) { const int u = wq_next(P_ctl + CW_Q + 2 * 64, slot, F.tid); if (u >= 512) break; attn_sample_unit(F, P, u); }
    if (MIX_MASK & 8) { Frame F2 = F; asm volatile("" : "+v"(F2.tid), "+v"(F2.lane));
        for (;;) { const int u = wq_next(P_ctl + CW_Q + 3 * 64, slot, F2.tid); if (u >= 1024) break; ssd_sample_unit(F2, P, u); } }
}

__device__ __forceinline__ void p3_ssd_norm(const Frame& F, const Ptrs& P) {
    const int gw = F.bid * NWAVES + F.wave, NGW = F.G * NWAVES;
    for (int m = gw; m < M; m += NGW) { const float rstd = 1.0f / sqrtf(P_ssq[m] * (1.0f / 2048.0f) + EPS); u32x4* mp = (u32x4*)(P_MIX + (size_t)m * DM + 2048) + F.lane;
#pragma unroll
        for (int j = 0; j < 4; ++j) { float f[8]; unpack8(mp[64 * j], f);
#pragma unroll
            for (int i = 0; i < 8; ++i) f[i] *= rstd;
            mp[64 * j] = pack8(f); } }
}
__device__ __forceinline__ void p5_ffn_norm(const Frame& F, const Ptrs& P) {
    const int gw = F.bid * NWAVES + F.wave, NGW = F.G * NWAVES;
    for (int m = gw; m < M; m += NGW) rms_row_to_bf16(P_out + (size_t)m * DM, P_ffn_nw, P_XN + (size_t)m * DM, F.lane);
}
__device__ __forceinline__ void p7_conv_act(const Frame& F, const Ptrs& P) {
    constexpr int NCC = DFF / 8; const int ntask = (M / 8) * NCC;
    for (int task = F.bid * 512 + F.tid; task < ntask; task += F.G * 512) {
        const int cc = task % NCC, rb = task / NCC, j0 = cc * 8, gcol = 256 * (j0 >> 7) + (j0 & 127), r0 = rb * 8;
        float w0[8], w1[8], w2[8], bb[8], pm2[8], pm1[8];
#pragma unroll
        for (int i = 0; i < 8; ++i) { w0[i] = P_fconv_w[j0 + i]; w1[i] = P_fconv_w[DFF + j0 + i]; w2[i] = P_fconv_w[2 * DFF + j0 + i]; bb[i] = P_fconv_b[j0 + i]; pm2[i] = 0.f; pm1[i] = 0.f; }
        if (r0 < MP) { if ((r0 & (SEQ - 1)) != 0) { unpack8(*(const u32x4*)(P_GU + (size_t)(r0 - 2) * NGU + gcol), pm2); unpack8(*(const u32x4*)(P_GU + (size_t)(r0 - 1) * NGU + gcol), pm1); } }
        else { const int bs = (r0 - MP) >> 3;
#pragma unroll
            for (int i = 0; i < 8; ++i) { pm2[i] = P_st_ffn[((size_t)bs * 2 + 0) * DFF + j0 + i]; pm1[i] = P_st_ffn[((size_t)bs * 2 + 1) * DFF + j0 + i]; } }
#pragma unroll
        for (int t = 0; t < 8; ++t) { const int r = r0 + t; float g[8], u[8], a[8];
            unpack8(*(const u32x4*)(P_GU + (size_t)r * NGU + gcol), g); unpack8(*(const u32x4*)(P_GU + (size_t)r * NGU + gcol + 128), u);
#pragma unroll
            for (int i = 0; i < 8; ++i) a[i] = silu_f(bb[i] + w0[i] * pm2[i] + w1[i] * pm1[i] + w2[i] * g[i]) * u[i];
            *(u32x4*)(P_ACT + (size_t)r * DFF + j0) = pack8(a);
            if (r < MP) { const int pos = r & (SEQ - 1); if (pos >= SEQ - 2) { float* o = P_out + O_PFFN + ((size_t)(r >> 11) * 2 + (pos - (SEQ - 2))) * DFF + j0;
                *(f32x4*)o = (f32x4){g[0], g[1], g[2], g[3]}; *(f32x4*)(o + 4) = (f32x4){g[4], g[5], g[6], g[7]}; } }
            else if (t >= 6) { float* o = P_out + O_SFFN + ((size_t)((r0 - MP) >> 3) * 2 + (t - 6)) * DFF + j0; *(f32x4*)o = (f32x4){g[0], g[1], g[2], g[3]}; *(f32x4*)(o + 4) = (f32x4){g[4], g[5], g[6], g[7]}; }
#pragma unroll
            for (int i = 0; i < 8; ++i) { pm2[i] = pm1[i]; pm1[i] = g[i]; } }
    }
}

__global__ void __launch_bounds__(NWAVES * 64, 2) hymba_fwd(Args args) {
    extern __shared__ __attribute__((aligned(16))) unsigned char lds_raw[];
    Frame F; F.lds = (LAS unsigned char*)lds_raw; F.tid = threadIdx.x; F.lane = F.tid & 63; F.wave = __builtin_amdgcn_readfirstlane(F.tid >> 6); F.G = KARG->grid; F.bid = blockIdx.x;
    volatile LAS unsigned* MISC = (volatile LAS unsigned*)(F.lds + MISC_OFF);
    Ptrs P;
    for (int u = F.tid; u < (LDS_BYTES - LDSCTL_OFF) / 4; u += NWAVES * 64) ((LAS unsigned*)(F.lds + LDSCTL_OFF))[u] = 0u;
    __syncthreads();
    if (N_LAUNCHES == 1) (void)xcd_barrier_post((unsigned*)(P_ctl + CW_BAR), MISC + 8);
    const int lo = KARG->ph_lo, hi = KARG->ph_hi;
#ifndef PHASE_MASK
#define PHASE_MASK 0x1ff
#endif
#define IN(k) ((((PHASE_MASK) >> (k)) & 1) && lo <= (k) && (k) < hi)
#define SEAM(k) do { if (IN(k) && IN((k) + 1)) { XcdBarrier b_; b_.bar = (unsigned*)(P_ctl + CW_BAR); b_.x = xb_xcc_id(); b_.st = MISC + 8; xcd_barrier(b_); } } while (0)

    if (IN(0)) { p0_prologue(F, P); } SEAM(0);
    if (IN(1)) {
        pg8::Gemm g{P_XN, P_W1, M, LDP, DM}; pg8::StaticOrder S; S.init(M, LDP, F.G, F.bid);
        pg8::EpiStoreBf16 E{P_PROJ, LDP};
        pg8::gemm_phase<pg8::EpiStoreBf16, pg8::StaticOrder, PG8_ALIGN, PG8_SP2>(F.lds + RING_OFF, g, S, E);
    } SEAM(1);
    if (IN(2)) { p2_mixer(F, P, MISC + 4); } SEAM(2);
    if (IN(3)) { p3_ssd_norm(F, P); } SEAM(3);
    if (IN(4)) {
        pg8::Gemm g{P_MIX, P_W2, M, DM, DM}; pg8::StaticOrder S; S.init(M, DM, F.G, F.bid);
        pg8::EpiResF32 E{P_x_prompt, P_x_sample, MP, P_out, DM};
        pg8::gemm_phase<pg8::EpiResF32, pg8::StaticOrder, PG8_ALIGN, PG8_SP2>(F.lds + RING_OFF, g, S, E);
    } SEAM(4);
    if (IN(5)) { p5_ffn_norm(F, P); } SEAM(5);
    if (IN(6)) {
        pg8::Gemm g{P_XN, P_W3, M, NGU, DM}; pg8::StaticOrder S; S.init(M, NGU, F.G, F.bid);
        pg8::EpiStoreBf16 E{P_GU, NGU};
        pg8::gemm_phase<pg8::EpiStoreBf16, pg8::StaticOrder, PG8_ALIGN, PG8_SP2>(F.lds + RING_OFF, g, S, E);
    } SEAM(6);
    if (IN(7)) { p7_conv_act(F, P); } SEAM(7);
    if (IN(8)) {
        pg8::Gemm g{P_ACT, P_W4, M, DM, DFF}; pg8::StaticOrder S; S.init(M, DM, F.G, F.bid);
        pg8::EpiResF32 E{P_out, P_out, M, P_out, DM};
        pg8::gemm_phase<pg8::EpiResF32, pg8::StaticOrder, PG8_ALIGN, PG8_SP2>(F.lds + RING_OFF, g, S, E);
    }
#undef IN
#undef SEAM
}

extern "C" void kernel_launch(void* const* d_in, const int* in_sizes, int n_in, void* d_out, int out_size, void* d_ws, size_t ws_size, hipStream_t stream) {
    static int grid = 0;
    if (grid == 0) {
        if (n_in != 26 || (size_t)out_size != O_END || ws_size < WS_END) { fprintf(stderr, "kernel_launch: unexpected shapes: n_in %d out %d ws %zu (need %zu); nothing launched\n", n_in, out_size, ws_size, (size_t)WS_END); grid = -1; return; }
        int dev = 0, cus = 0, per_cu = 0;
        if (hipGetDevice(&dev) != hipSuccess || hipDeviceGetAttribute(&cus, hipDeviceAttributeMultiprocessorCount, dev) != hipSuccess) { grid = -1; return; }
        if (hipFuncSetAttribute((const void*)hymba_fwd, hipFuncAttributeMaxDynamicSharedMemorySize, LDS_BYTES) != hipSuccess) { fprintf(stderr, "kernel_launch: hipFuncSetAttribute failed\n"); grid = -1; return; }
        if (hipOccupancyMaxActiveBlocksPerMultiprocessor(&per_cu, (const void*)hymba_fwd, NWAVES * 64, LDS_BYTES) != hipSuccess || per_cu < 1) { fprintf(stderr, "kernel_launch: occupancy query reports %d blocks per CU\n", per_cu); }
        (void)hipGetLastError();
        grid = cus;
    }
    if (grid < 0) return;
    if (hipMemsetAsync((char*)d_ws + WS_CTL, 0, CTL_ZERO_BYTES, stream) != hipSuccess) return;
    Args a{};
    for (int i = 0; i < 26; ++i) a.in[i] = (const float*)d_in[i];
    a.out = (float*)d_out; a.ws = (unsigned char*)d_ws; a.grid = grid; a.pad = 0;
    if (N_LAUNCHES == 1) { a.ph_lo = 0; a.ph_hi = N_PHASES; hipLaunchKernelGGL(hymba_fwd, dim3(grid), dim3(NWAVES * 64), LDS_BYTES, stream, a); }
    else { for (int li = 0; li < N_PHASES; ++li) { a.ph_lo = li; a.ph_hi = li + 1; hipLaunchKernelGGL(hymba_fwd, dim3(grid), dim3(NWAVES * 64), LDS_BYTES, stream, a); } }
}
```

Before: 3.885 ms.

## Split-K the decode-row tail of out/down GEMMs and defer weight transposes into GEMM tails

Phases 4 and 8 now handle the decode (sample) rows separately. Each of their 256x256 tiles is split into four K-pieces whose fp32 partials go to a workspace slab, which is summed in the FFN-norm phase and in a new final reduce phase. This aims to fix load imbalance in the last wave of tiles, at the cost of extra slab traffic and an added grid barrier. Transposition of the FFN weights is moved out of the prologue into blocks left idle at the end of the proj and gate/up GEMMs. The change also adds repeat macros for the prologue and mixer that are off by default.

```diff
diff --git a/kernel.hip b/kernel.hip
--- a/kernel.hip
+++ b/kernel.hip
@@ -13,17 +13,17 @@
 __host__ __device__ __forceinline__ void stage_rc(int b, int& R, int& C) { const int st = b / 1024, sb = b % 1024, swz = sb ^ (((sb >> 9) & 1) << 5); R = (st >> 1) * 16 + swz / 64; C = (st & 1) * 32 + (swz % 64) / 2; }
 __host__ __device__ __forceinline__ int perm32(int rho) { const int n = rho >> 4, i = rho & 15; return 8 * (i >> 2) + 4 * n + (i & 3); }
 
-struct Unit { int pm, pn; };
+struct Unit { int pm, pn, kt0, nt, aux; };
 struct Gemm { const bf16_t* A; const bf16_t* Bt; int M, N, K; };
 
 struct StaticOrder {
-    int nM, nN, nwg, G, c;
-    __host__ __device__ void init(int M, int N, int G_, int c_) { nM = M / BM; nN = N / BM; nwg = nM * nN; G = G_; c = c_; }
+    int nM, nN, nwg, G, c, ntf, pm0;
+    __host__ __device__ void init(int M, int N, int G_, int c_, int K_ = 0, int pm0_ = 0) { nM = M / BM; nN = N / BM; nwg = nM * nN; G = G_; c = c_; ntf = K_ / BK; pm0 = pm0_; }
     __host__ __device__ bool next(int i, Unit& u) const {
         const long L = (long)i * G + c; if (L >= nwg) return false;
         int wgid = (int)L; { const int q = nwg / NXCD, r = nwg % NXCD, xcd = wgid % NXCD, off = wgid / NXCD; wgid = (xcd < r ? xcd * (q + 1) : r * (q + 1) + (xcd - r) * q) + off; }
         const int nig = WGM * nN, gid = wgid / nig, fm = gid * WGM, gsz = (nM - fm) < WGM ? (nM - fm) : WGM;
-        u.pm = fm + ((wgid % nig) % gsz); u.pn = (wgid % nig) / gsz; return true;
+        u.pm = pm0 + fm + ((wgid % nig) % gsz); u.pn = (wgid % nig) / gsz; u.kt0 = 0; u.nt = ntf; u.aux = 0; return true;
     }
     __device__ __forceinline__ void a_ready(const Unit&) const {}
     __device__ __forceinline__ void done(const Unit&) const {}
@@ -64,10 +64,37 @@
                 if (m & 1) asm volatile("" ::: "memory"); }
     }
 };
+
+struct EpiSlab {
+    static constexpr bool PERM = false, AFTER_DRAIN = false;
+    float* slab;
+    __device__ __forceinline__ void operator()(const f32x4 (&acc)[2][2][4][2], const Unit& u, int wr, int wc, int fr, int fq) const {
+        float* sp = slab + (size_t)u.aux * 65536 + (wr * 64 + fr) * 256 + wc * 32 + 4 * fq;
+#pragma unroll
+        for (int ai = 0; ai < 2; ++ai)
+#pragma unroll
+            for (int m = 0; m < 4; ++m)
+#pragma unroll
+                for (int bj = 0; bj < 2; ++bj)
+#pragma unroll
+                    for (int n = 0; n < 2; ++n) *(f32x4*)(sp + (ai * HALF + m * 16) * 256 + bj * HALF + n * 16) = acc[ai][bj][m][n];
+    }
+};
+struct PieceOrder {
+    int G, c, pm0, nN, npieces, ntA, ntB;
+    __device__ __forceinline__ bool next(int i, Unit& u) const {
+        const int L = i * G + c; if (L >= npieces) return false;
+        const int kp = L & 3, tile = L >> 2; u.pn = tile % nN; u.pm = pm0 + tile / nN; u.aux = L;
+        if (kp < 2) { u.nt = ntA; u.kt0 = kp * ntA; } else { u.nt = ntB; u.kt0 = 2 * ntA + (kp - 2) * ntB; }
+        return true;
+    }
+    __device__ __forceinline__ void a_ready(const Unit&) const {}
+    __device__ __forceinline__ void done(const Unit&) const {}
+};
 template <class Epi, class Sched, bool ALIGN_EPI = false, bool SP2 = false>
 __device__ __forceinline__ void gemm_phase(PG8_LAS unsigned char* lds, const Gemm g, const Sched& S, const Epi& E) {
     const int tid = threadIdx.x, wid = __builtin_amdgcn_readfirstlane(tid >> 6), lane = tid & 63, wr = wid >> 2, wc = wid & 3, fr = lane & 15, fq = lane >> 4;
-    const int K = g.K, nt = K / BK;
+    const int K = g.K; int nt;
     unsigned voffA[2], voffB[2];
 #pragma unroll
     for (int i = 0; i < 2; ++i) { int R, C; stage_rc(tid * 16 + i * 8192, R, C); const int Rb = Epi::PERM ? ((R & ~31) + perm32(R & 31)) : R;
@@ -91,6 +118,7 @@
 #define PG8_SCHED __builtin_amdgcn_sched_barrier(0)
     Unit cur, nxt; int ui = 0;
     if (!S.next(0, cur)) return;
+    nt = cur.nt;
     f32x4 acc[2][2][4][2];
 #pragma unroll
     for (int a = 0; a < 2; ++a)
@@ -101,7 +129,7 @@
 #pragma unroll
                 for (int n = 0; n < 2; ++n) acc[a][b][m][n] = (f32x4){0.f, 0.f, 0.f, 0.f};
     bf16x8 At[4][2], B0[2][2], B1[2][2];
-    const char* cA = (const char*)g.A + (size_t)cur.pm * tstep; const char* cB = (const char*)g.Bt + (size_t)cur.pn * tstep;
+    const char* cA = (const char*)g.A + (size_t)cur.pm * tstep + (size_t)cur.kt0 * kstep; const char* cB = (const char*)g.Bt + (size_t)cur.pn * tstep + (size_t)cur.kt0 * kstep;
     S.a_ready(cur);
     if constexpr (SP2) {
         PG8_STAGE(PG8_SB(0, 0), cB, voffB); PG8_STAGE(PG8_SB(0, 1), cB + hstep, voffB); PG8_STAGE(PG8_SA(0, 0), cA, voffA); PG8_STAGE(PG8_SA(0, 1), cA + hstep, voffA);
@@ -118,7 +146,7 @@
     }
     for (;;) {
         const bool has_next = S.next(ui + 1, nxt);
-        const char* nA = has_next ? (const char*)g.A + (size_t)nxt.pm * tstep : cA; const char* nB = has_next ? (const char*)g.Bt + (size_t)nxt.pn * tstep : cB;
+        const char* nA = has_next ? (const char*)g.A + (size_t)nxt.pm * tstep + (size_t)nxt.kt0 * kstep : cA; const char* nB = has_next ? (const char*)g.Bt + (size_t)nxt.pn * tstep + (size_t)nxt.kt0 * kstep : cB;
         for (int t = 0; t < nt; t += 2) {
             const bool last = (t == nt - 2);
             const char* a1 = cA + (size_t)(t + 1) * kstep;
@@ -164,7 +192,7 @@
                 for (int m = 0; m < 4; ++m)
 #pragma unroll
                     for (int n = 0; n < 2; ++n) acc[a][b][m][n] = (f32x4){0.f, 0.f, 0.f, 0.f};
-        cur = nxt; cA = nA; cB = nB; ++ui;
+        cur = nxt; cA = nA; cB = nB; ++ui; nt = cur.nt;
         if constexpr (ALIGN_EPI) { if (wr == 1) PG8_BAR; }
     }
     PG8_WAIT_V(0);
@@ -193,7 +221,7 @@
 #define MK_N_LAUNCHES 1
 #endif
 constexpr int N_LAUNCHES = MK_N_LAUNCHES;
-constexpr int N_PHASES = 9;
+constexpr int N_PHASES = 10;
 constexpr int NWAVES = 8;
 
 constexpr int DM = 4096, SEQ = 2048, NBP = 4, MP = NBP * SEQ, NBS = 128, LS = 8, MS = NBS * LS, M = MP + MS;
@@ -215,6 +243,7 @@
 constexpr size_t WS_MIX = 605 * MiB;
 constexpr size_t WS_GU = 332 * MiB;
 constexpr size_t WS_ACT = 719 * MiB;
+constexpr size_t WS_SLAB = 332 * MiB;
 constexpr size_t WS_END = 913 * MiB;
 static_assert(WS_W3 + (size_t)NGU * DM * 2 <= WS_W4 && WS_W4 + (size_t)DM * DFF * 2 <= WS_XN && WS_XN + (size_t)M * DM * 2 <= WS_W1 && WS_W1 + (size_t)LDP * DM * 2 <= WS_W2 &&
               WS_W2 + (size_t)DM * DM * 2 <= WS_PROJ && WS_PROJ + (size_t)M * LDP * 2 <= WS_MIX && WS_MIX + (size_t)M * DM * 2 <= WS_ACT && WS_GU + (size_t)M * NGU * 2 <= WS_ACT &&
@@ -400,31 +429,52 @@
         *(u32x4*)(WT + (size_t)(rb + n) * K + k0 + 8 * c) = o; }
     LDS_WAIT(); asm volatile("" ::: "memory");
 }
-__device__ __forceinline__ void rms_row_to_bf16(const float* xrow, const float* w, bf16* orow, int lane) {
-    const f32x4* xr = (const f32x4*)xrow + lane; f32x4 v[16]; float s = 0.f;
-#pragma unroll
-    for (int j = 0; j < 16; ++j) { v[j] = xr[64 * j]; s += (v[j].x * v[j].x + v[j].y * v[j].y) + (v[j].z * v[j].z + v[j].w * v[j].w); }
+__device__ __forceinline__ void rms_regs_to_bf16(const f32x4 (&v)[16], const float* w, bf16* orow, int lane) {
+    float s = 0.f;
+#pragma unroll
+    for (int j = 0; j < 16; ++j) s += (v[j].x * v[j].x + v[j].y * v[j].y) + (v[j].z * v[j].z + v[j].w * v[j].w);
     const float rstd = 1.0f / sqrtf(wave_sum(s) * (1.0f / DM) + EPS);
     const f32x4* wr = (const f32x4*)w + lane; u32x2* o8 = (u32x2*)orow + lane;
 #pragma unroll
     for (int j = 0; j < 16; ++j) { const f32x4 wv = wr[64 * j]; u32x2 o; o.x = cvtpk(v[j].x * rstd * wv.x, v[j].y * rstd * wv.y); o.y = cvtpk(v[j].z * rstd * wv.z, v[j].w * rstd * wv.w); o8[64 * j] = o; }
 }
+__device__ __forceinline__ void rms_row_to_bf16(const float* xrow, const float* w, bf16* orow, int lane) {
+    const f32x4* xr = (const f32x4*)xrow + lane; f32x4 v[16];
+#pragma unroll
+    for (int j = 0; j < 16; ++j) v[j] = xr[64 * j];
+    rms_regs_to_bf16(v, w, orow, lane);
+}
+constexpr int I_1 = (DM / 64) * (9248 / 32), I_2 = (DM / 64) * (DM / 32), I_3 = (DM / 64) * (DFF / 32), I_4 = (DFF / 64) * (DM / 32);
+template <int WHICH> __device__ __forceinline__ void convert_weights(const Frame& F, int gw, int ngw) {
+    LAS float* scr = (LAS float*)(F.lds + RING_OFF + F.wave * 16384);
+    constexpr int NIT = WHICH == 0 ? I_1 + I_2 : (WHICH == 3 ? 2 * I_3 : I_4);
+    for (int it = gw; it < NIT; it += ngw) {
+        if (WHICH == 0) { if (it < I_1) p0_transpose_item(P_w_in, DM, 9248, P_W1, 0, scr, it, F.lane); else p0_transpose_item(P_w_out, DM, DM, P_W2, 0, scr, it - I_1, F.lane); }
+        else if (WHICH == 3) { if (it < I_3) p0_transpose_item(P_w_gate, DM, DFF, P_W3, 1, scr, it, F.lane); else p0_transpose_item(P_w_up, DM, DFF, P_W3, 2, scr, it - I_3, F.lane); }
+        else p0_transpose_item(P_w_down, DFF, DM, P_W4, 0, scr, it, F.lane);
+    }
+}
+template <int WHICH> __device__ __forceinline__ void tail_filler(const Frame& F, int nunits) {
+    const int extra = nunits % F.G; const int first = extra, nhelp = F.G - extra;
+    if (F.bid >= first) convert_weights<WHICH>(F, (F.bid - first) * NWAVES + F.wave, nhelp * NWAVES);
+}
 __device__ __forceinline__ void p0_prologue(const Frame& F, const Ptrs& P) {
-    LAS float* scr = (LAS float*)(F.lds + RING_OFF + F.wave * 16384);
     const int gw = F.bid * NWAVES + F.wave, NGW = F.G * NWAVES;
-    constexpr int I_1 = (DM / 64) * (9248 / 32), I_2 = (DM / 64) * (DM / 32), I_3 = (DM / 64) * (DFF / 32), I_4 = (DFF / 64) * (DM / 32);
-    constexpr int NITEMS = I_1 + I_2 + 2 * I_3 + I_4;
-    for (int it = gw; it < NITEMS; it += NGW) {
-        int r = it;
-        if (r < I_1) { p0_transpose_item(P_w_in, DM, 9248, P_W1, 0, scr, r, F.lane); continue; } r -= I_1;
-        if (r < I_2) { p0_transpose_item(P_w_out, DM, DM, P_W2, 0, scr, r, F.lane); continue; } r -= I_2;
-        if (r < I_3) { p0_transpose_item(P_w_gate, DM, DFF, P_W3, 1, scr, r, F.lane); continue; } r -= I_3;
-        if (r < I_3) { p0_transpose_item(P_w_up, DM, DFF, P_W3, 2, scr, r, F.lane); continue; } r -= I_3;
-        p0_transpose_item(P_w_down, DFF, DM, P_W4, 0, scr, r, F.lane);
-    }
+    convert_weights<0>(F, gw, NGW);
     for (int m = gw; m < M; m += NGW) { const float* xr = (m < MP) ? P_x_prompt + (size_t)m * DM : P_x_sample + (size_t)(m - MP) * DM; rms_row_to_bf16(xr, P_mix_nw, P_XN + (size_t)m * DM, F.lane); }
 }
 
+#ifndef NREP_P0
+#define NREP_P0 1
+#endif
+#ifndef NREP_MIX
+#define NREP_MIX 1
+#endif
+#if NREP_MIX > 1
+#define SSQ_REP_OFF (*(volatile LAS unsigned*)(F.lds + MISC_OFF + 20))
+#else
+#define SSQ_REP_OFF 0
+#endif
 constexpr int KS = 272, VS = 320;
 __device__ __forceinline__ int t5_bucket(int n) { if (n < 16) return n; const float v = logf((float)n / 16.0f) / 2.0794415f * 16.0f; const int l = 16 + (int)v; return l < 31 ? l : 31; }
 
@@ -647,7 +697,7 @@
                 u32x2 w; w.x = cvtpk(g0 * nw.x, g1 * nw.y); w.y = cvtpk(g2 * nw.z, g3 * nw.w);
                 *(u32x2*)(P_MIX + (size_t)row * DM + 2048 + h * 64 + 32 * pt + 8 * r4 + 4 * hi) = w; }
             ssq += __shfl_xor(ssq, 32);
-            if (hi == 0) atomicAdd(P_ssq + row, ssq);
+            if (hi == 0) atomicAdd(P_ssq + SSQ_REP_OFF + row, ssq);
         }
         __syncthreads();
         {
@@ -707,14 +757,14 @@
         const int row = MP + b * 8 + t;
         const float x = XC[t * 256 + hh * 64 + p], z = ZC[t * 256 + hh * 64 + p]; const float yg = (yt + Dh * x) * silu_f(z);
         const float ss = wave_sum(valid ? yg * yg : 0.f);
-        if (F.lane == 0) atomicAdd(P_ssq + row, ss);
+        if (F.lane == 0) atomicAdd(P_ssq + SSQ_REP_OFF + row, ss);
         if (valid) P_MIX[(size_t)row * DM + 2048 + h * 64 + p] = (bf16)(cvtpk(yg * nw, 0.f) & 0xffffu);
     }
 #pragma unroll
     for (int i = 0; i < 16; ++i) *(f32x4*)(P_out + O_SSSM + sofs + (size_t)(2 * i) * 128) = hreg[i];
 }
 
-__device__ __forceinline__ void p2_mixer(const Frame& F, const Ptrs& P, volatile LAS unsigned* slot) {
+__device__ __forceinline__ void p2_mixer(const Frame& F, const Ptrs& P, volatile LAS unsigned* slot, int rep) {
     {
         LAS float* TB = (LAS float*)(F.lds + TB_OFF);
         for (int i = F.tid; i < 16 * 128; i += 512) { const int hd = i >> 7, dist = i & 127; TB[i] = P_rel_bias[t5_bucket(dist) * 16 + hd] * LOG2E; }
@@ -722,11 +772,11 @@
 #ifndef MIX_MASK
 #define MIX_MASK 15
 #endif
-    if (MIX_MASK & 1) for (;;) { const int u = wq_next(P_ctl + CW_Q + 0 * 64, slot, F.tid); if (u >= 128) break; ssd_prompt_unit(F, P, u); }
-    if (MIX_MASK & 2) for (;;) { const int u = wq_next(P_ctl + CW_Q + 1 * 64, slot, F.tid); if (u >= 512) break; attn_prompt_unit(F, P, u); }
-    if (MIX_MASK & 4) for (;;) { const int u = wq_next(P_ctl + CW_Q + 2 * 64, slot, F.tid); if (u >= 512) break; attn_sample_unit(F, P, u); }
+    if (MIX_MASK & 1) for (;;) { const int u = wq_next(P_ctl + CW_Q + (0 + 4 * rep) * 64, slot, F.tid); if (u >= 128) break; ssd_prompt_unit(F, P, u); }
+    if (MIX_MASK & 2) for (;;) { const int u = wq_next(P_ctl + CW_Q + (1 + 4 * rep) * 64, slot, F.tid); if (u >= 512) break; attn_prompt_unit(F, P, u); }
+    if (MIX_MASK & 4) for (;;) { const int u = wq_next(P_ctl + CW_Q + (2 + 4 * rep) * 64, slot, F.tid); if (u >= 512) break; attn_sample_unit(F, P, u); }
     if (MIX_MASK & 8) { Frame F2 = F; asm volatile("" : "+v"(F2.tid), "+v"(F2.lane));
-        for (;;) { const int u = wq_next(P_ctl + CW_Q + 3 * 64, slot, F2.tid); if (u >= 1024) break; ssd_sample_unit(F2, P, u); } }
+        for (;;) { const int u = wq_next(P_ctl + CW_Q + (3 + 4 * rep) * 64, slot, F2.tid); if (u >= 1024) break; ssd_sample_unit(F2, P, u); } }
 }
 
 __device__ __forceinline__ void p3_ssd_norm(const Frame& F, const Ptrs& P) {
@@ -738,9 +788,29 @@
             for (int i = 0; i < 8; ++i) f[i] *= rstd;
             mp[64 * j] = pack8(f); } }
 }
+__device__ __forceinline__ size_t slab_off(int rs, int c, int kp) { return ((size_t)(((rs >> 8) * 16 + (c >> 8)) * 4 + kp)) * 65536 + (size_t)(rs & 255) * 256 + (c & 255); }
 __device__ __forceinline__ void p5_ffn_norm(const Frame& F, const Ptrs& P) {
     const int gw = F.bid * NWAVES + F.wave, NGW = F.G * NWAVES;
-    for (int m = gw; m < M; m += NGW) rms_row_to_bf16(P_out + (size_t)m * DM, P_ffn_nw, P_XN + (size_t)m * DM, F.lane);
+    for (int m = gw; m < M; m += NGW) {
+        if (m >= MP) { const int rs = m - MP; const float* slab = (const float*)(P_ws + WS_SLAB); f32x4 v[16];
+#pragma unroll
+            for (int j = 0; j < 16; ++j) { const int c = 4 * (F.lane + 64 * j); v[j] = *(const f32x4*)(P_x_sample + (size_t)rs * DM + c);
+#pragma unroll
+                for (int kp = 0; kp < 4; ++kp) v[j] += *(const f32x4*)(slab + slab_off(rs, c, kp));
+                *(f32x4*)(P_out + (size_t)m * DM + c) = v[j]; }
+            rms_regs_to_bf16(v, P_ffn_nw, P_XN + (size_t)m * DM, F.lane);
+        } else rms_row_to_bf16(P_out + (size_t)m * DM, P_ffn_nw, P_XN + (size_t)m * DM, F.lane);
+    }
+}
+__device__ __forceinline__ void p9_final_reduce(const Frame& F, const Ptrs& P) {
+    const int gw = F.bid * NWAVES + F.wave, NGW = F.G * NWAVES; const float* slab = (const float*)(P_ws + WS_SLAB);
+    for (int rs = gw; rs < MS; rs += NGW) {
+#pragma unroll 4
+        for (int j = 0; j < 16; ++j) { const int c = 4 * (F.lane + 64 * j); float* o = P_out + (size_t)(MP + rs) * DM + c; f32x4 v = *(const f32x4*)o;
+#pragma unroll
+            for (int kp = 0; kp < 4; ++kp) v += *(const f32x4*)(slab + slab_off(rs, c, kp));
+            *(f32x4*)o = v; }
+    }
 }
 __device__ __forceinline__ void p7_conv_act(const Frame& F, const Ptrs& P) {
     constexpr int NCC = DFF / 8; const int ntask = (M / 8) * NCC;
@@ -777,36 +847,43 @@
     if (N_LAUNCHES == 1) (void)xcd_barrier_post((unsigned*)(P_ctl + CW_BAR), MISC + 8);
     const int lo = KARG->ph_lo, hi = KARG->ph_hi;
 #ifndef PHASE_MASK
-#define PHASE_MASK 0x1ff
+#define PHASE_MASK 0x3ff
 #endif
 #define IN(k) ((((PHASE_MASK) >> (k)) & 1) && lo <= (k) && (k) < hi)
 #define SEAM(k) do { if (IN(k) && IN((k) + 1)) { XcdBarrier b_; b_.bar = (unsigned*)(P_ctl + CW_BAR); b_.x = xb_xcc_id(); b_.st = MISC + 8; xcd_barrier(b_); } } while (0)
 
-    if (IN(0)) { p0_prologue(F, P); } SEAM(0);
+    if (IN(0)) { for (int rep = 0; rep < NREP_P0; ++rep) p0_prologue(F, P); } SEAM(0);
     if (IN(1)) {
-        pg8::Gemm g{P_XN, P_W1, M, LDP, DM}; pg8::StaticOrder S; S.init(M, LDP, F.G, F.bid);
+        pg8::Gemm g{P_XN, P_W1, M, LDP, DM}; pg8::StaticOrder S; S.init(M, LDP, F.G, F.bid, DM);
         pg8::EpiStoreBf16 E{P_PROJ, LDP};
         pg8::gemm_phase<pg8::EpiStoreBf16, pg8::StaticOrder, PG8_ALIGN, PG8_SP2>(F.lds + RING_OFF, g, S, E);
+        tail_filler<3>(F, (M / 256) * (LDP / 256));
     } SEAM(1);
-    if (IN(2)) { p2_mixer(F, P, MISC + 4); } SEAM(2);
+    if (IN(2)) { for (int rep = NREP_MIX - 1; rep >= 0; --rep) { if (F.tid == 0) MISC[5] = (unsigned)(rep * M); __syncthreads(); p2_mixer(F, P, MISC + 4, rep); } } SEAM(2);
     if (IN(3)) { p3_ssd_norm(F, P); } SEAM(3);
     if (IN(4)) {
-        pg8::Gemm g{P_MIX, P_W2, M, DM, DM}; pg8::StaticOrder S; S.init(M, DM, F.G, F.bid);
-        pg8::EpiResF32 E{P_x_prompt, P_x_sample, MP, P_out, DM};
-        pg8::gemm_phase<pg8::EpiResF32, pg8::StaticOrder, PG8_ALIGN, PG8_SP2>(F.lds + RING_OFF, g, S, E);
+        pg8::Gemm g{P_MIX, P_W2, M, DM, DM};
+        { pg8::StaticOrder S; S.init(MP, DM, F.G, F.bid, DM); pg8::EpiResF32 E{P_x_prompt, P_x_sample, MP, P_out, DM};
+          pg8::gemm_phase<pg8::EpiResF32, pg8::StaticOrder, PG8_ALIGN, PG8_SP2>(F.lds + RING_OFF, g, S, E); }
+        { pg8::PieceOrder S{F.G, F.bid, MP / 256, DM / 256, 4 * (MS / 256) * (DM / 256), 16, 16}; pg8::EpiSlab E{(float*)(P_ws + WS_SLAB)};
+          pg8::gemm_phase<pg8::EpiSlab, pg8::PieceOrder, PG8_ALIGN, PG8_SP2>(F.lds + RING_OFF, g, S, E); }
     } SEAM(4);
     if (IN(5)) { p5_ffn_norm(F, P); } SEAM(5);
     if (IN(6)) {
-        pg8::Gemm g{P_XN, P_W3, M, NGU, DM}; pg8::StaticOrder S; S.init(M, NGU, F.G, F.bid);
+        pg8::Gemm g{P_XN, P_W3, M, NGU, DM}; pg8::StaticOrder S; S.init(M, NGU, F.G, F.bid, DM);
         pg8::EpiStoreBf16 E{P_GU, NGU};
         pg8::gemm_phase<pg8::EpiStoreBf16, pg8::StaticOrder, PG8_ALIGN, PG8_SP2>(F.lds + RING_OFF, g, S, E);
+        tail_filler<4>(F, (M / 256) * (NGU / 256));
     } SEAM(6);
     if (IN(7)) { p7_conv_act(F, P); } SEAM(7);
     if (IN(8)) {
-        pg8::Gemm g{P_ACT, P_W4, M, DM, DFF}; pg8::StaticOrder S; S.init(M, DM, F.G, F.bid);
-        pg8::EpiResF32 E{P_out, P_out, M, P_out, DM};
-        pg8::gemm_phase<pg8::EpiResF32, pg8::StaticOrder, PG8_ALIGN, PG8_SP2>(F.lds + RING_OFF, g, S, E);
-    }
+        pg8::Gemm g{P_ACT, P_W4, M, DM, DFF};
+        { pg8::StaticOrder S; S.init(MP, DM, F.G, F.bid, DFF); pg8::EpiResF32 E{P_out, P_out, M, P_out, DM};
+          pg8::gemm_phase<pg8::EpiResF32, pg8::StaticOrder, PG8_ALIGN, PG8_SP2>(F.lds + RING_OFF, g, S, E); }
+        { pg8::PieceOrder S{F.G, F.bid, MP / 256, DM / 256, 4 * (MS / 256) * (DM / 256), 44, 42}; pg8::EpiSlab E{(float*)(P_ws + WS_SLAB)};
+          pg8::gemm_phase<pg8::EpiSlab, pg8::PieceOrder, PG8_ALIGN, PG8_SP2>(F.lds + RING_OFF, g, S, E); }
+    } SEAM(8);
+    if (IN(9)) { p9_final_reduce(F, P); }
 #undef IN
 #undef SEAM
 }
```

Result: faster. 3.607 ms (-7.2%).
